# Kernel optimization log

Measured on AMD Instinct MI355X. Metric: run time of the kernel, lower is better.

## Reference

```python
"""One inference step of a chunk-causal hybrid streaming encoder (DEPTH layers).

Per layer (sandwich RMSNorm around every sub-layer):
  h = x + 1/2 * post(SwiGLU_1(pre(x)))                      macaron half-step FFN
  u = pre(h); one combined projection u @ w_in -> q/k/v of two head groups:
      A: chunk-band attention, 8 heads x 64, each frame reads its own chunk and the
         previous 8 chunks, learned per-head bias on clipped relative distance
      B: differential attention, 4 heads (q/k halves 2x64, v 128), ALiBi, chunk-causal
  gates = sigmoid(u @ w_gate + b_gate) (one D_MODEL gate per branch)
  h = h + post((g_A * (y_A @ w_br_a) + g_B * (y_B @ w_br_b)) @ w_out)
  h = h + post(MemCrossAttn(pre(h), mem K/V))              4 heads over 256 memory tokens
  y = h + 1/2 * post(SwiGLU_2(pre(h)))                      macaron half-step FFN

Inputs:
  x_prompt (BATCH, SEQ, D_MODEL)              first SEQ frames of new streams, positions 0..SEQ-1
  x_sample (DEC_BATCH, DEC_SEQ, D_MODEL)      next frames, positions PAST_LEN..PAST_LEN+DEC_SEQ-1
  cache_a_k/v (DEPTH, DEC_BATCH, min(A_WINDOW, PAST_LEN), A_HEADS, A_HEAD_DIM)  band buffer of mixer A
  cache_b_k  (DEPTH, DEC_BATCH, PAST_LEN, B_HEADS, 2, B_HEAD_DIM)               mixer B keys (two halves)
  cache_b_v  (DEPTH, DEC_BATCH, PAST_LEN, B_HEADS, B_VDIM)                      mixer B values
  cache_mem_k/v (DEPTH, DEC_BATCH, M_TOKENS, M_HEADS, M_HEAD_DIM)               memory keys / values
  mem_prompt (BATCH, M_TOKENS, D_MODEL)       memory tokens of the prompt group
  weights with a leading DEPTH axis.

Returns (y_prompt, y_sample,
  a_k_prompt, a_v_prompt   (DEPTH, BATCH, min(A_WINDOW, SEQ), A_HEADS, A_HEAD_DIM)
  b_k_prompt               (DEPTH, BATCH, SEQ, B_HEADS, 2, B_HEAD_DIM)
  b_v_prompt               (DEPTH, BATCH, SEQ, B_HEADS, B_VDIM)
  mem_k_prompt, mem_v_prompt (DEPTH, BATCH, M_TOKENS, M_HEADS, M_HEAD_DIM)
  a_k_sample, a_v_sample   (DEPTH, DEC_BATCH, min(A_WINDOW, PAST_LEN), A_HEADS, A_HEAD_DIM)  updated band buffer
  b_k_sample               (DEPTH, DEC_BATCH, DEC_SEQ, B_HEADS, 2, B_HEAD_DIM)               new rows
  b_v_sample               (DEPTH, DEC_BATCH, DEC_SEQ, B_HEADS, B_VDIM)                      new rows)
"""
import math
import jax, jax.numpy as jnp
from jax import lax
import numpy as np

D_MODEL = 1024
BATCH = 2
SEQ = 16384
DEPTH = 1
DEC_BATCH = 32
DEC_SEQ = 16
PAST_LEN = 4096

CHUNK = 64
A_HEADS = 8
A_HEAD_DIM = 64
A_WIDTH = A_HEADS * A_HEAD_DIM
A_PREV_CHUNKS = 8
A_WINDOW = (A_PREV_CHUNKS + 1) * CHUNK
A_REL_MAX = 2 * CHUNK
B_HEADS = 4
B_HEAD_DIM = 64
B_VDIM = 2 * B_HEAD_DIM
B_WIDTH = B_HEADS * B_VDIM
M_TOKENS = 256
M_HEADS = 4
M_HEAD_DIM = D_MODEL // M_HEADS
D_FF = 2816
N_BRANCH = 2
IN_COLS = 3 * A_WIDTH + 3 * B_WIDTH
IN_SPLITS = [A_WIDTH, 2 * A_WIDTH, 3 * A_WIDTH, 3 * A_WIDTH + B_WIDTH, 3 * A_WIDTH + 2 * B_WIDTH]
Q_BLOCK = 128
N_NORMS = 9
NORM_EPS = 1e-6
NEG_INF = -1e30


def rmsnorm(x, g):
    x32 = x.astype(jnp.float32)
    y = x32 * lax.rsqrt(jnp.mean(x32 * x32, axis=-1, keepdims=True) + NORM_EPS)
    return (y * g.astype(jnp.float32)).astype(x.dtype)


def swiglu(x, w_up, w_down):
    gate, up = jnp.split(x @ w_up, 2, axis=-1)
    return (jax.nn.silu(gate) * up) @ w_down


def alibi_slopes():
    return jnp.asarray(2.0 ** (-8.0 * np.arange(1, B_HEADS + 1) / B_HEADS), dtype=jnp.float32)


def band_attend(q, k, v, pos_q, pos_k, rel_bias):
    cq = pos_q[:, None] // CHUNK
    ck = pos_k[None, :] // CHUNK
    ok = (pos_k[None, :] >= 0) & (ck <= cq) & (ck >= cq - A_PREV_CHUNKS)
    rel = jnp.clip(pos_q[:, None] - pos_k[None, :], -A_REL_MAX, A_REL_MAX) + A_REL_MAX
    bias = rel_bias.astype(jnp.float32)[:, rel]
    s = jnp.einsum('nqhd,nkhd->nhqk', q, k).astype(jnp.float32) * (A_HEAD_DIM ** -0.5) + bias
    p = jax.nn.softmax(jnp.where(ok, s, NEG_INF), axis=-1).astype(v.dtype)
    return jnp.einsum('nhqk,nkhd->nqhd', p, v)


def band_attn_prompt(q, k, v, rel_bias):
    n, s_len = q.shape[:2]
    nc = s_len // CHUNK
    pad = A_PREV_CHUNKS * CHUNK
    kp = jnp.pad(k, ((0, 0), (pad, 0), (0, 0), (0, 0)))
    vp = jnp.pad(v, ((0, 0), (pad, 0), (0, 0), (0, 0)))
    qc = q.reshape(n, nc, CHUNK, A_HEADS, A_HEAD_DIM).swapaxes(0, 1)

    def one_chunk(args):
        c, qi = args
        kb = lax.dynamic_slice_in_dim(kp, c * CHUNK, A_WINDOW, axis=1)
        vb = lax.dynamic_slice_in_dim(vp, c * CHUNK, A_WINDOW, axis=1)
        pos_q = c * CHUNK + jnp.arange(CHUNK, dtype=jnp.int32)
        pos_k = (c - A_PREV_CHUNKS) * CHUNK + jnp.arange(A_WINDOW, dtype=jnp.int32)
        return band_attend(qi, kb, vb, pos_q, pos_k, rel_bias)

    o = lax.map(one_chunk, (jnp.arange(nc, dtype=jnp.int32), qc))
    return o.swapaxes(0, 1).reshape(n, s_len, A_HEADS, A_HEAD_DIM)


def diff_attend(q, k, v, pos_q, pos_k, lam, subln_g, lam_init):
    ok = (pos_k[None, :] // CHUNK) <= (pos_q[:, None] // CHUNK)
    dist = jnp.abs(pos_q[:, None] - pos_k[None, :]).astype(jnp.float32)
    bias = -alibi_slopes()[:, None, None] * dist
    s = jnp.einsum('nqhcd,nkhcd->nhcqk', q, k).astype(jnp.float32) * (B_HEAD_DIM ** -0.5) + bias[:, None]
    p = jax.nn.softmax(jnp.where(ok, s, NEG_INF), axis=-1)
    w = (p[:, :, 0] - lam * p[:, :, 1]).astype(v.dtype)
    o = jnp.einsum('nhqk,nkhe->nqhe', w, v)
    return rmsnorm(o, subln_g) * (1.0 - lam_init)


def diff_attn_prompt(q, k, v, lam, subln_g, lam_init):
    n, s_len = q.shape[:2]
    nb = s_len // Q_BLOCK
    pos_k = jnp.arange(s_len, dtype=jnp.int32)
    qb = q.reshape(n, nb, Q_BLOCK, B_HEADS, 2, B_HEAD_DIM).swapaxes(0, 1)

    def one_block(args):
        i, qi = args
        pos_q = i * Q_BLOCK + jnp.arange(Q_BLOCK, dtype=jnp.int32)
        return diff_attend(qi, k, v, pos_q, pos_k, lam, subln_g, lam_init)

    o = lax.map(one_block, (jnp.arange(nb, dtype=jnp.int32), qb))
    return o.swapaxes(0, 1).reshape(n, s_len, B_HEADS, B_VDIM)


def mem_kv(mem, g, w_mkv):
    n, m, _ = mem.shape
    k, v = jnp.split(rmsnorm(mem, g) @ w_mkv, 2, axis=-1)
    return k.reshape(n, m, M_HEADS, M_HEAD_DIM), v.reshape(n, m, M_HEADS, M_HEAD_DIM)


def mem_attend(xn, mk, mv, w_mq, w_mo):
    n, t, _ = xn.shape
    q = (xn @ w_mq).reshape(n, t, M_HEADS, M_HEAD_DIM)
    s = jnp.einsum('nqhd,nkhd->nhqk', q, mk).astype(jnp.float32) * (M_HEAD_DIM ** -0.5)
    p = jax.nn.softmax(s, axis=-1).astype(mv.dtype)
    o = jnp.einsum('nhqk,nkhd->nqhd', p, mv).reshape(n, t, D_MODEL)
    return o @ w_mo


def pre_mixer(x, g, up1, down1, w_in, w_gate, b_gate):
    h = x + 0.5 * rmsnorm(swiglu(rmsnorm(x, g[0]), up1, down1), g[1])
    u = rmsnorm(h, g[2])
    n, t, _ = u.shape
    qa, ka, va, qb, kb, vb = jnp.split(u @ w_in, IN_SPLITS, axis=-1)
    qa = qa.reshape(n, t, A_HEADS, A_HEAD_DIM)
    ka = ka.reshape(n, t, A_HEADS, A_HEAD_DIM)
    va = va.reshape(n, t, A_HEADS, A_HEAD_DIM)
    qb = qb.reshape(n, t, B_HEADS, 2, B_HEAD_DIM)
    kb = kb.reshape(n, t, B_HEADS, 2, B_HEAD_DIM)
    vb = vb.reshape(n, t, B_HEADS, B_VDIM)
    gates = jax.nn.sigmoid((u @ w_gate + b_gate).astype(jnp.float32)).astype(u.dtype)
    gates = gates.reshape(n, t, N_BRANCH, D_MODEL)
    return h, gates, qa, ka, va, qb, kb, vb


def post_mixer(h, ya, yb, gates, mk, mv, g, w_br_a, w_br_b, w_out, w_mq, w_mo, up2, down2):
    n, t, _ = h.shape
    merged = (gates[:, :, 0] * (ya.reshape(n, t, A_WIDTH) @ w_br_a)
              + gates[:, :, 1] * (yb.reshape(n, t, B_WIDTH) @ w_br_b))
    h = h + rmsnorm(merged @ w_out, g[3])
    h = h + rmsnorm(mem_attend(rmsnorm(h, g[4]), mk, mv, w_mq, w_mo), g[5])
    return h + 0.5 * rmsnorm(swiglu(rmsnorm(h, g[7]), up2, down2), g[8])


def _normal(k, shape, scale):
    return jax.random.normal(k, shape, jnp.float32) * scale


def setup_inputs(seed: int = 0) -> dict:
    key = jax.random.key(seed)
    ks = jax.random.split(key, 32)
    la = min(A_WINDOW, PAST_LEN)
    d_in = D_MODEL ** -0.5
    return {
        'x_prompt': _normal(ks[0], (BATCH, SEQ, D_MODEL), 1.0),
        'x_sample': _normal(ks[1], (DEC_BATCH, DEC_SEQ, D_MODEL), 1.0),
        'cache_a_k': _normal(ks[2], (DEPTH, DEC_BATCH, la, A_HEADS, A_HEAD_DIM), 1.0),
        'cache_a_v': _normal(ks[3], (DEPTH, DEC_BATCH, la, A_HEADS, A_HEAD_DIM), 1.0),
        'cache_b_k': _normal(ks[4], (DEPTH, DEC_BATCH, PAST_LEN, B_HEADS, 2, B_HEAD_DIM), 1.0),
        'cache_b_v': _normal(ks[5], (DEPTH, DEC_BATCH, PAST_LEN, B_HEADS, B_VDIM), 1.0),
        'cache_mem_k': _normal(ks[6], (DEPTH, DEC_BATCH, M_TOKENS, M_HEADS, M_HEAD_DIM), 1.0),
        'cache_mem_v': _normal(ks[7], (DEPTH, DEC_BATCH, M_TOKENS, M_HEADS, M_HEAD_DIM), 1.0),
        'mem_prompt': _normal(ks[8], (BATCH, M_TOKENS, D_MODEL), 1.0),
        'w_in': _normal(ks[9], (DEPTH, D_MODEL, IN_COLS), d_in),
        'w_gate': _normal(ks[10], (DEPTH, D_MODEL, N_BRANCH * D_MODEL), d_in),
        'b_gate': _normal(ks[11], (DEPTH, N_BRANCH * D_MODEL), 0.1),
        'rel_bias': _normal(ks[12], (DEPTH, A_HEADS, 2 * A_REL_MAX + 1), 0.5),
        'lam_qk': _normal(ks[13], (DEPTH, 4, B_HEAD_DIM), 0.1),
        'subln_g': 1.0 + _normal(ks[14], (DEPTH, B_VDIM), 0.05),
        'w_br_a': _normal(ks[15], (DEPTH, A_WIDTH, D_MODEL), A_WIDTH ** -0.5),
        'w_br_b': _normal(ks[16], (DEPTH, B_WIDTH, D_MODEL), B_WIDTH ** -0.5),
        'w_out': _normal(ks[17], (DEPTH, D_MODEL, D_MODEL), d_in),
        'w_mq': _normal(ks[18], (DEPTH, D_MODEL, D_MODEL), d_in),
        'w_mkv': _normal(ks[19], (DEPTH, D_MODEL, 2 * D_MODEL), d_in),
        'w_mo': _normal(ks[20], (DEPTH, D_MODEL, D_MODEL), d_in),
        'norm_g': 1.0 + _normal(ks[21], (DEPTH, N_NORMS, D_MODEL), 0.05),
        'ffn1_up': _normal(ks[22], (DEPTH, D_MODEL, 2 * D_FF), d_in),
        'ffn1_down': _normal(ks[23], (DEPTH, D_FF, D_MODEL), D_FF ** -0.5),
        'ffn2_up': _normal(ks[24], (DEPTH, D_MODEL, 2 * D_FF), d_in),
        'ffn2_down': _normal(ks[25], (DEPTH, D_FF, D_MODEL), D_FF ** -0.5),
    }


def reference(x_prompt, x_sample, cache_a_k, cache_a_v, cache_b_k, cache_b_v, cache_mem_k, cache_mem_v,
              mem_prompt, w_in, w_gate, b_gate, rel_bias, lam_qk, subln_g, w_br_a, w_br_b, w_out,
              w_mq, w_mkv, w_mo, norm_g, ffn1_up, ffn1_down, ffn2_up, ffn2_down):
    s_len = x_prompt.shape[1]
    t_len = x_sample.shape[1]
    past = cache_b_k.shape[2]
    l_a = cache_a_k.shape[2]
    keep_a = min(A_WINDOW, s_len)
    pos_q_s = past + jnp.arange(t_len, dtype=jnp.int32)
    pos_k_sa = jnp.concatenate([past - l_a + jnp.arange(l_a, dtype=jnp.int32), pos_q_s])
    pos_k_sb = jnp.arange(past + t_len, dtype=jnp.int32)

    xp, xs = x_prompt, x_sample
    ak_p, av_p, bk_p, bv_p, mk_p, mv_p = [], [], [], [], [], []
    ak_s, av_s, bk_s, bv_s = [], [], [], []
    for l in range(DEPTH):
        g = norm_g[l]
        lam_init = 0.8 - 0.6 * math.exp(-0.3 * l)
        lq = lam_qk[l].astype(jnp.float32)
        lam = jnp.exp(jnp.sum(lq[0] * lq[1])) - jnp.exp(jnp.sum(lq[2] * lq[3])) + lam_init

        h, gates, qa, ka, va, qb, kb, vb = pre_mixer(xp, g, ffn1_up[l], ffn1_down[l], w_in[l], w_gate[l], b_gate[l])
        ya = band_attn_prompt(qa, ka, va, rel_bias[l])
        yb = diff_attn_prompt(qb, kb, vb, lam, subln_g[l], lam_init)
        mk, mv = mem_kv(mem_prompt, g[6], w_mkv[l])
        xp = post_mixer(h, ya, yb, gates, mk, mv, g, w_br_a[l], w_br_b[l], w_out[l], w_mq[l], w_mo[l],
                        ffn2_up[l], ffn2_down[l])
        ak_p.append(ka[:, s_len - keep_a:])
        av_p.append(va[:, s_len - keep_a:])
        bk_p.append(kb)
        bv_p.append(vb)
        mk_p.append(mk)
        mv_p.append(mv)

        h, gates, qa, ka, va, qb, kb, vb = pre_mixer(xs, g, ffn1_up[l], ffn1_down[l], w_in[l], w_gate[l], b_gate[l])
        ka_all = jnp.concatenate([cache_a_k[l], ka], axis=1)
        va_all = jnp.concatenate([cache_a_v[l], va], axis=1)
        ya = band_attend(qa, ka_all, va_all, pos_q_s, pos_k_sa, rel_bias[l])
        kb_all = jnp.concatenate([cache_b_k[l], kb], axis=1)
        vb_all = jnp.concatenate([cache_b_v[l], vb], axis=1)
        yb = diff_attend(qb, kb_all, vb_all, pos_q_s, pos_k_sb, lam, subln_g[l], lam_init)
        xs = post_mixer(h, ya, yb, gates, cache_mem_k[l], cache_mem_v[l], g, w_br_a[l], w_br_b[l], w_out[l],
                        w_mq[l], w_mo[l], ffn2_up[l], ffn2_down[l])
        ak_s.append(ka_all[:, ka_all.shape[1] - l_a:])
        av_s.append(va_all[:, va_all.shape[1] - l_a:])
        bk_s.append(kb)
        bv_s.append(vb)

    return (xp, xs,
            jnp.stack(ak_p), jnp.stack(av_p), jnp.stack(bk_p), jnp.stack(bv_p), jnp.stack(mk_p), jnp.stack(mv_p),
            jnp.stack(ak_s), jnp.stack(av_s), jnp.stack(bk_s), jnp.stack(bv_s))
```

## Files before the change

kernel.hip:

```cpp
#include <hip/hip_runtime.h>
#include <hip/hip_cooperative_groups.h>
#include <cstdio>
#include <cstdint>
namespace cg = cooperative_groups;
#ifndef MK_MULTI
#define MK_MULTI 0
#endif
namespace pg8 {
#define PG8_LAS __attribute__((address_space(3)))
typedef unsigned short bf16_t;
typedef short bf16x8 __attribute__((ext_vector_type(8)));
typedef float f32x4 __attribute__((ext_vector_type(4)));
typedef unsigned u32x4 __attribute__((ext_vector_type(4)));
constexpr int BM = 256, BK = 64, HALF = 128, HTB = HALF * BK * 2  , STAGE_BYTES = 8 * HTB, NXCD = 8, WGM = 8;

__host__ __device__ __forceinline__ int lds_byte(int r, int c) { const int st = (r >> 4) * 2 + (c >> 5), rr = r & 15, cc = c & 31, ob = rr * 64 + cc * 2; return st * 1024 + (ob ^ (((ob >> 9) & 1) << 5)); }
__host__ __device__ __forceinline__ void stage_rc(int b, int& R, int& C) { const int st = b / 1024, sb = b % 1024, swz = sb ^ (((sb >> 9) & 1) << 5); R = (st >> 1) * 16 + swz / 64; C = (st & 1) * 32 + (swz % 64) / 2; }
__host__ __device__ __forceinline__ int perm32(int rho) { const int n = rho >> 4, i = rho & 15; return 8 * (i >> 2) + 4 * n + (i & 3); }

struct Unit { int pm, pn; };
struct Gemm { const bf16_t* A; const bf16_t* Bt; int M, N, K; };

struct StaticOrder {
    int nM, nN, nwg, G, c;
    __host__ __device__ void init(int M, int N, int G_, int c_) { nM = M / BM; nN = N / BM; nwg = nM * nN; G = G_; c = c_; }
    __host__ __device__ bool next(int i, Unit& u) const {
        const long L = (long)i * G + c; if (L >= nwg) return false;
        int wgid = (int)L; { const int q = nwg / NXCD, r = nwg % NXCD, xcd = wgid % NXCD, off = wgid / NXCD; wgid = (xcd < r ? xcd * (q + 1) : r * (q + 1) + (xcd - r) * q) + off; }
        const int nig = WGM * nN, gid = wgid / nig, fm = gid * WGM, gsz = (nM - fm) < WGM ? (nM - fm) : WGM;
        u.pm = fm + ((wgid % nig) % gsz); u.pn = (wgid % nig) / gsz; return true;
    }
    __device__ __forceinline__ void a_ready(const Unit&) const {}
    __device__ __forceinline__ void done(const Unit&) const {}
};

__device__ __forceinline__ unsigned cvt_pk_bf16(float lo, float hi) { unsigned r; asm volatile("v_cvt_pk_bf16_f32 %0, %1, %2" : "=v"(r) : "v"(lo), "v"(hi)); return r; }
typedef float f32x2 __attribute__((ext_vector_type(2)));
template <class Epi, class Sched, bool ALIGN_EPI = false, bool SP2 = false>
__device__ __forceinline__ void gemm_phase(PG8_LAS unsigned char* lds, const Gemm g, const Sched& S, const Epi& E) {
    const int tid = threadIdx.x, wid = __builtin_amdgcn_readfirstlane(tid >> 6), lane = tid & 63, wr = wid >> 2, wc = wid & 3, fr = lane & 15, fq = lane >> 4;
    const int K = g.K, nt = K / BK;
    unsigned voffA[2], voffB[2];
#pragma unroll
    for (int i = 0; i < 2; ++i) { int R, C; stage_rc(tid * 16 + i * 8192, R, C); const int Rb = Epi::PERM ? ((R & ~31) + perm32(R & 31)) : R;
        voffA[i] = (unsigned)(R * K + C) * 2u; voffB[i] = (unsigned)(Rb * K + C) * 2u; }
    const size_t kstep = (size_t)(BK * 2);
    const size_t hstep = (size_t)HALF * K * 2;
    const size_t tstep = 2 * hstep;
    const unsigned ldsw = (unsigned)wid * 1024u;
    const int aoff = lds_byte(wr * 64 + fr, fq * 8), boff = lds_byte(wc * 32 + fr, fq * 8);
#define PG8_SA(b, h) (((b) * 2 + (h)) * HTB)
#define PG8_SB(b, h) ((4 + (b) * 2 + (h)) * HTB)
#define PG8_STAGE(bufoff, gbase, voff) do { _Pragma("unroll") for (int _i = 0; _i < 2; ++_i) \
        __builtin_amdgcn_global_load_lds((const unsigned*)((const char*)(gbase) + (voff)[_i]), (PG8_LAS unsigned*)(lds + (bufoff) + ldsw + _i * 8192), 16, 0, 0); } while (0)
#define PG8_LDA(dst, b, h) do { _Pragma("unroll") for (int m = 0; m < 4; ++m) _Pragma("unroll") for (int k = 0; k < 2; ++k) dst[m][k] = *(const PG8_LAS bf16x8*)(lds + PG8_SA(b, h) + aoff + m * 2048 + k * 1024); } while (0)
#define PG8_LDB(dst, b, h) do { _Pragma("unroll") for (int n = 0; n < 2; ++n) _Pragma("unroll") for (int k = 0; k < 2; ++k) dst[n][k] = *(const PG8_LAS bf16x8*)(lds + PG8_SB(b, h) + boff + n * 2048 + k * 1024); } while (0)
#define PG8_MMA(ai, bj, At, Bt) do { __builtin_amdgcn_s_setprio(1); _Pragma("unroll") for (int m = 0; m < 4; ++m) _Pragma("unroll") for (int n = 0; n < 2; ++n) _Pragma("unroll") for (int k = 0; k < 2; ++k) \
        acc[ai][bj][m][n] = __builtin_amdgcn_mfma_f32_16x16x32_bf16(Bt[n][k], At[m][k], acc[ai][bj][m][n], 0, 0, 0); __builtin_amdgcn_s_setprio(0); } while (0)
#define PG8_WAIT_V(n) asm volatile("s_waitcnt vmcnt(" #n ")" ::: "memory")
#define PG8_WAIT_L(n) asm volatile("s_waitcnt lgkmcnt(" #n ")" ::: "memory")
#define PG8_BAR __builtin_amdgcn_s_barrier()
#define PG8_SCHED __builtin_amdgcn_sched_barrier(0)
    Unit cur, nxt; int ui = 0;
    if (!S.next(0, cur)) return;
    f32x4 acc[2][2][4][2];
#pragma unroll
    for (int a = 0; a < 2; ++a)
#pragma unroll
        for (int b = 0; b < 2; ++b)
#pragma unroll
            for (int m = 0; m < 4; ++m)
#pragma unroll
                for (int n = 0; n < 2; ++n) acc[a][b][m][n] = (f32x4){0.f, 0.f, 0.f, 0.f};
    bf16x8 At[4][2], B0[2][2], B1[2][2];
    const char* cA = (const char*)g.A + (size_t)cur.pm * tstep; const char* cB = (const char*)g.Bt + (size_t)cur.pn * tstep;
    S.a_ready(cur);
    if constexpr (SP2) {
        PG8_STAGE(PG8_SB(0, 0), cB, voffB); PG8_STAGE(PG8_SB(0, 1), cB + hstep, voffB); PG8_STAGE(PG8_SA(0, 0), cA, voffA); PG8_STAGE(PG8_SA(0, 1), cA + hstep, voffA);
        if (wr == 1) PG8_BAR;
        PG8_WAIT_V(2); PG8_BAR;
        PG8_STAGE(PG8_SB(1, 0), cB + kstep, voffB); PG8_STAGE(PG8_SA(1, 0), cA + kstep, voffA); PG8_STAGE(PG8_SB(1, 1), cB + hstep + kstep, voffB);
        PG8_WAIT_V(6); PG8_BAR;
    } else {
        PG8_STAGE(PG8_SB(0, 0), cB, voffB); PG8_STAGE(PG8_SA(0, 0), cA, voffA); PG8_STAGE(PG8_SB(0, 1), cB + hstep, voffB); PG8_STAGE(PG8_SA(0, 1), cA + hstep, voffA);
        if (wr == 1) PG8_BAR;
        PG8_WAIT_V(4); PG8_BAR;
        PG8_STAGE(PG8_SB(1, 0), cB + kstep, voffB); PG8_STAGE(PG8_SA(1, 0), cA + kstep, voffA); PG8_STAGE(PG8_SB(1, 1), cB + hstep + kstep, voffB);
        PG8_WAIT_V(6); PG8_BAR;
    }
    for (;;) {
        const bool has_next = S.next(ui + 1, nxt);
        const char* nA = has_next ? (const char*)g.A + (size_t)nxt.pm * tstep : cA; const char* nB = has_next ? (const char*)g.Bt + (size_t)nxt.pn * tstep : cB;
        for (int t = 0; t < nt; t += 2) {
            const bool last = (t == nt - 2);
            const char* a1 = cA + (size_t)(t + 1) * kstep;
            const char* a2 = last ? nA : cA + (size_t)(t + 2) * kstep; const char* b2 = last ? nB : cB + (size_t)(t + 2) * kstep;
            const char* a3 = a2 + kstep; const char* b3 = b2 + kstep;
            if (last && has_next) S.a_ready(nxt);
            if constexpr (SP2) {
            PG8_LDB(B0, 0, 0); PG8_LDB(B1, 0, 1); PG8_SCHED; PG8_LDA(At, 0, 0); PG8_STAGE(PG8_SA(1, 1), a1 + hstep, voffA);
            PG8_WAIT_V(8); PG8_WAIT_L(0); PG8_BAR; PG8_MMA(0, 0, At, B0); PG8_MMA(0, 1, At, B1); PG8_BAR; PG8_SCHED;
            PG8_LDA(At, 0, 1); PG8_STAGE(PG8_SB(0, 0), b2, voffB); PG8_STAGE(PG8_SB(0, 1), b2 + hstep, voffB); PG8_STAGE(PG8_SA(0, 0), a2, voffA);
            PG8_WAIT_V(8); PG8_WAIT_L(0); PG8_BAR; PG8_MMA(1, 0, At, B0); PG8_MMA(1, 1, At, B1); PG8_BAR; PG8_SCHED;
            PG8_LDB(B0, 1, 0); PG8_LDB(B1, 1, 1); PG8_SCHED; PG8_LDA(At, 1, 0); PG8_STAGE(PG8_SA(0, 1), a2 + hstep, voffA);
            PG8_WAIT_V(8); PG8_WAIT_L(0); PG8_BAR; PG8_MMA(0, 0, At, B0); PG8_MMA(0, 1, At, B1); PG8_BAR; PG8_SCHED;
            PG8_LDA(At, 1, 1); PG8_STAGE(PG8_SB(1, 0), b3, voffB); PG8_STAGE(PG8_SB(1, 1), b3 + hstep, voffB); PG8_STAGE(PG8_SA(1, 0), a3, voffA);
            PG8_WAIT_V(8); PG8_WAIT_L(0); PG8_BAR; PG8_MMA(1, 0, At, B0); PG8_MMA(1, 1, At, B1); PG8_BAR; PG8_SCHED;
            } else {
            PG8_LDB(B0, 0, 0); PG8_SCHED; PG8_LDA(At, 0, 0); PG8_STAGE(PG8_SA(1, 1), a1 + hstep, voffA);
            PG8_WAIT_L(8); PG8_BAR; PG8_WAIT_L(0); PG8_MMA(0, 0, At, B0); PG8_BAR; PG8_SCHED;
            PG8_LDB(B1, 0, 1); PG8_STAGE(PG8_SB(0, 0), b2, voffB);
            PG8_BAR; PG8_WAIT_L(0); PG8_MMA(0, 1, At, B1); PG8_BAR;
            PG8_LDA(At, 0, 1); PG8_STAGE(PG8_SA(0, 0), a2, voffA);
            PG8_BAR; PG8_WAIT_L(0); PG8_MMA(1, 0, At, B0); PG8_BAR; PG8_SCHED;
            PG8_STAGE(PG8_SB(0, 1), b2 + hstep, voffB);
            PG8_WAIT_V(6); PG8_BAR; PG8_MMA(1, 1, At, B1); PG8_BAR;
            PG8_LDB(B0, 1, 0); PG8_SCHED; PG8_LDA(At, 1, 0); PG8_STAGE(PG8_SA(0, 1), a2 + hstep, voffA);
            PG8_WAIT_L(8); PG8_BAR; PG8_WAIT_L(0); PG8_MMA(0, 0, At, B0); PG8_BAR; PG8_SCHED;
            PG8_LDB(B1, 1, 1); PG8_STAGE(PG8_SB(1, 0), b3, voffB);
            PG8_BAR; PG8_WAIT_L(0); PG8_MMA(0, 1, At, B1); PG8_BAR;
            PG8_LDA(At, 1, 1); PG8_STAGE(PG8_SA(1, 0), a3, voffA);
            PG8_BAR; PG8_WAIT_L(0); PG8_MMA(1, 0, At, B0); PG8_BAR; PG8_SCHED;
            PG8_STAGE(PG8_SB(1, 1), b3 + hstep, voffB);
            PG8_WAIT_V(6); PG8_BAR; PG8_MMA(1, 1, At, B1); PG8_BAR;
            }
        }
        if constexpr (ALIGN_EPI) { if (wr == 0) PG8_BAR; }
        if constexpr (!Epi::AFTER_DRAIN) { E(acc, cur, wr, wc, fr, fq); S.done(cur); }
        if (!has_next) break;
#pragma unroll
        for (int a = 0; a < 2; ++a)
#pragma unroll
            for (int b = 0; b < 2; ++b)
#pragma unroll
                for (int m = 0; m < 4; ++m)
#pragma unroll
                    for (int n = 0; n < 2; ++n) acc[a][b][m][n] = (f32x4){0.f, 0.f, 0.f, 0.f};
        cur = nxt; cA = nA; cB = nB; ++ui;
        if constexpr (ALIGN_EPI) { if (wr == 1) PG8_BAR; }
    }
    PG8_WAIT_V(0);
    if constexpr (!ALIGN_EPI) { if (wr == 0) PG8_BAR; }
    PG8_BAR;
    if constexpr (Epi::AFTER_DRAIN) { E.fused(acc, cur, wr, wc, fr, fq, lds, wid, lane); S.done(cur); }
#undef PG8_SA
#undef PG8_SB
#undef PG8_STAGE
#undef PG8_LDA
#undef PG8_LDB
#undef PG8_MMA
#undef PG8_WAIT_V
#undef PG8_WAIT_L
#undef PG8_BAR
#undef PG8_SCHED
}
}

#define LAS __attribute__((address_space(3)))
typedef unsigned short bf16_t;
typedef short bf16x8 __attribute__((ext_vector_type(8)));
typedef short s16x4 __attribute__((ext_vector_type(4)));
typedef float f32x4 __attribute__((ext_vector_type(4)));
typedef float f32x16 __attribute__((ext_vector_type(16)));
typedef unsigned u32x4 __attribute__((ext_vector_type(4)));
typedef unsigned u32x2 __attribute__((ext_vector_type(2)));
typedef float f32x2_t __attribute__((ext_vector_type(2))); typedef __bf16 bf16x2_t __attribute__((ext_vector_type(2)));
__device__ __forceinline__ unsigned cvt_pk_bf16(float lo, float hi) { f32x2_t v = {lo, hi}; bf16x2_t b = __builtin_convertvector(v, bf16x2_t); return __builtin_bit_cast(unsigned, b); }

constexpr int DM = 1024, SEQ = 16384, NB = 2, DB = 32, DS = 16, PAST = 4096, LA = 576;
constexpr int MP = NB * SEQ, MS = DB * DS, MT = MP + MS;
constexpr int DFF = 2816, NUP = 2 * DFF, NIN = 3072, NGATE = 2048, NING = NIN + NGATE, MEMT = 256;
constexpr float EPS = 1e-6f, LOG2E = 1.4426950408889634f;
static_assert(MT % 256 == 0, "rows");

constexpr size_t O_YP = 0, O_YS = O_YP + (size_t)MP * DM, O_AKP = O_YS + (size_t)MS * DM, O_AVP = O_AKP + (size_t)NB * LA * 512,
    O_BKP = O_AVP + (size_t)NB * LA * 512, O_BVP = O_BKP + (size_t)MP * 512, O_MKP = O_BVP + (size_t)MP * 512, O_MVP = O_MKP + (size_t)NB * MEMT * DM,
    O_AKS = O_MVP + (size_t)NB * MEMT * DM, O_AVS = O_AKS + (size_t)DB * LA * 512, O_BKS = O_AVS + (size_t)DB * LA * 512, O_BVS = O_BKS + (size_t)MS * 512,
    O_END = O_BVS + (size_t)MS * 512;

constexpr size_t MiB = 1u << 20;
constexpr size_t WS_CTL = 0;
constexpr size_t WS_UP1 = 1 * MiB, WS_DN1 = WS_UP1 + 11 * MiB, WS_ING = WS_DN1 + 6 * MiB, WS_BRA = WS_ING + 10 * MiB, WS_BRB = WS_BRA + 1 * MiB,
    WS_OUT = WS_BRB + 1 * MiB, WS_MQ = WS_OUT + 2 * MiB, WS_MKV = WS_MQ + 2 * MiB, WS_MO = WS_MKV + 4 * MiB, WS_UP2 = WS_MO + 2 * MiB, WS_DN2 = WS_UP2 + 11 * MiB,
    WS_MKB = WS_DN2 + 6 * MiB, WS_MEMN = WS_MKB + 2 * MiB, WS_XN = WS_MEMN + 1 * MiB, WS_ACT = WS_XN + 65 * MiB, WS_DF = WS_ACT + 179 * MiB,
    WS_H = WS_DF + 130 * MiB, WS_QKV = WS_H + 130 * MiB, WS_GATES = WS_QKV + 195 * MiB, WS_YA = WS_GATES + 130 * MiB, WS_YB = WS_YA + 33 * MiB, WS_MKS = WS_YB + 33 * MiB, WS_END = WS_MKS + 32 * MiB;
static_assert(WS_END <= 1024 * MiB, "workspace map");

constexpr int LDS_BYTES = 147456;
constexpr int LDS_QW = 140 * 1024;

struct Args { const float* in[26]; float* out; unsigned char* ws; int ph_lo, ph_hi; };

__device__ __forceinline__ float bf_lo(unsigned u) { return __uint_as_float(u << 16); }
__device__ __forceinline__ float bf_hi(unsigned u) { return __uint_as_float(u & 0xffff0000u); }
__device__ __forceinline__ float wave_sum(float v) {
#pragma unroll
    for (int o = 1; o < 64; o <<= 1) v += __shfl_xor(v, o);
    return v;
}
__device__ __forceinline__ u32x4 pack8(const float* v) {
    u32x4 w; w.x = cvt_pk_bf16(v[0], v[1]); w.y = cvt_pk_bf16(v[2], v[3]); w.z = cvt_pk_bf16(v[4], v[5]); w.w = cvt_pk_bf16(v[6], v[7]); return w;
}

#define EPI_ROWS_BEGIN _Pragma("unroll") for (int ai = 0; ai < 2; ++ai) _Pragma("unroll") for (int m = 0; m < 4; ++m) { const int row = u.pm * 256 + ai * 128 + wr * 64 + m * 16 + fr;
#define EPI_ROWS_END }
#define EPI_V8(bj) float v[8]; { const f32x4 a0 = acc[ai][bj][m][0], a1 = acc[ai][bj][m][1]; v[0] = a0[0]; v[1] = a0[1]; v[2] = a0[2]; v[3] = a0[3]; v[4] = a1[0]; v[5] = a1[1]; v[6] = a1[2]; v[7] = a1[3]; }
typedef const f32x4 (&AccRef)[2][2][4][2];

struct EpiSwiglu {
    static constexpr bool PERM = true, AFTER_DRAIN = false; bf16_t* O;
    __device__ __forceinline__ void operator()(AccRef acc, const pg8::Unit& u, int wr, int wc, int fr, int fq) const {
        const int col = u.pn * 128 + wc * 32 + 8 * fq;
        EPI_ROWS_BEGIN
            float o[8];
#pragma unroll
            for (int n = 0; n < 2; ++n)
#pragma unroll
                for (int i = 0; i < 4; ++i) { const float g = acc[ai][0][m][n][i], up = acc[ai][1][m][n][i];
                    const float sg = g * __builtin_amdgcn_rcpf(1.0f + __builtin_amdgcn_exp2f(-g * LOG2E)); o[n * 4 + i] = sg * up; }
            *(u32x4*)(O + (size_t)row * DFF + col) = pack8(o);
        EPI_ROWS_END
    }
};
struct EpiF32 {
    static constexpr bool PERM = true, AFTER_DRAIN = false; float* O; int ldc;
    __device__ __forceinline__ void operator()(AccRef acc, const pg8::Unit& u, int wr, int wc, int fr, int fq) const {
        EPI_ROWS_BEGIN
#pragma unroll
            for (int bj = 0; bj < 2; ++bj) { float* p = O + (size_t)row * ldc + u.pn * 256 + bj * 128 + wc * 32 + 8 * fq;
                *(f32x4*)p = acc[ai][bj][m][0]; *(f32x4*)(p + 4) = acc[ai][bj][m][1]; }
        EPI_ROWS_END
    }
};
struct EpiBf16 {
    static constexpr bool PERM = true, AFTER_DRAIN = false; bf16_t* O; int ldc;
    __device__ __forceinline__ void operator()(AccRef acc, const pg8::Unit& u, int wr, int wc, int fr, int fq) const {
        EPI_ROWS_BEGIN
#pragma unroll
            for (int bj = 0; bj < 2; ++bj) { EPI_V8(bj); *(u32x4*)(O + (size_t)row * ldc + u.pn * 256 + bj * 128 + wc * 32 + 8 * fq) = pack8(v); }
        EPI_ROWS_END
    }
};
struct EpiBrA {
    static constexpr bool PERM = true, AFTER_DRAIN = false; const bf16_t* G; float* T;
    __device__ __forceinline__ void operator()(AccRef acc, const pg8::Unit& u, int wr, int wc, int fr, int fq) const {
        EPI_ROWS_BEGIN
#pragma unroll
            for (int bj = 0; bj < 2; ++bj) { const int col = u.pn * 256 + bj * 128 + wc * 32 + 8 * fq; EPI_V8(bj);
                const u32x4 g = *(const u32x4*)(G + (size_t)row * NGATE + col);
                f32x4 o0, o1; o0[0] = v[0] * bf_lo(g.x); o0[1] = v[1] * bf_hi(g.x); o0[2] = v[2] * bf_lo(g.y); o0[3] = v[3] * bf_hi(g.y);
                o1[0] = v[4] * bf_lo(g.z); o1[1] = v[5] * bf_hi(g.z); o1[2] = v[6] * bf_lo(g.w); o1[3] = v[7] * bf_hi(g.w);
                float* p = T + (size_t)row * DM + col; *(f32x4*)p = o0; *(f32x4*)(p + 4) = o1; }
        EPI_ROWS_END
    }
};
struct EpiBrB {
    static constexpr bool PERM = true, AFTER_DRAIN = false; const bf16_t* G; const float* T; bf16_t* O;
    __device__ __forceinline__ void operator()(AccRef acc, const pg8::Unit& u, int wr, int wc, int fr, int fq) const {
        EPI_ROWS_BEGIN
#pragma unroll
            for (int bj = 0; bj < 2; ++bj) { const int col = u.pn * 256 + bj * 128 + wc * 32 + 8 * fq; EPI_V8(bj);
                const u32x4 g = *(const u32x4*)(G + (size_t)row * NGATE + DM + col);
                const float* p = T + (size_t)row * DM + col; const f32x4 t0 = *(const f32x4*)p, t1 = *(const f32x4*)(p + 4);
                float o[8]; o[0] = t0[0] + v[0] * bf_lo(g.x); o[1] = t0[1] + v[1] * bf_hi(g.x); o[2] = t0[2] + v[2] * bf_lo(g.y); o[3] = t0[3] + v[3] * bf_hi(g.y);
                o[4] = t1[0] + v[4] * bf_lo(g.z); o[5] = t1[1] + v[5] * bf_hi(g.z); o[6] = t1[2] + v[6] * bf_lo(g.w); o[7] = t1[3] + v[7] * bf_hi(g.w);
                *(u32x4*)(O + (size_t)row * DM + col) = pack8(o); }
        EPI_ROWS_END
    }
};
struct EpiMemKV {
    static constexpr bool PERM = true, AFTER_DRAIN = false; float* out; bf16_t* MKB;
    __device__ __forceinline__ void operator()(AccRef acc, const pg8::Unit& u, int wr, int wc, int fr, int fq) const {
        EPI_ROWS_BEGIN
#pragma unroll
            for (int bj = 0; bj < 2; ++bj) { const int col = u.pn * 256 + bj * 128 + wc * 32 + 8 * fq; EPI_V8(bj);
                float* p = out + (col < DM ? O_MKP + (size_t)row * DM + col : O_MVP + (size_t)row * DM + (col - DM));
                *(f32x4*)p = acc[ai][bj][m][0]; *(f32x4*)(p + 4) = acc[ai][bj][m][1];
                *(u32x4*)(MKB + (size_t)row * 2048 + col) = pack8(v); }
        EPI_ROWS_END
    }
};
struct EpiInGate {
    static constexpr bool PERM = true, AFTER_DRAIN = false; bf16_t* QKV; bf16_t* G; const float* bg; float* out;
    __device__ __forceinline__ void operator()(AccRef acc, const pg8::Unit& u, int wr, int wc, int fr, int fq) const {
        const int region = u.pn >> 1;
        EPI_ROWS_BEGIN
            const bool samp = row >= MP;
#pragma unroll
            for (int bj = 0; bj < 2; ++bj) { const int col = u.pn * 256 + bj * 128 + wc * 32 + 8 * fq; EPI_V8(bj);
                if (u.pn < 12) {
                    *(u32x4*)(QKV + (size_t)row * NIN + col) = pack8(v);
                    const int cc = col - region * 512; float* p = nullptr;
                    if (region == 1 || region == 2) {
                        if (!samp) { const int n = row >> 14, t = row & (SEQ - 1); if (t >= SEQ - LA) p = out + (region == 1 ? O_AKP : O_AVP) + ((size_t)(n * LA + t - (SEQ - LA)) * 512 + cc); }
                        else { const int rs = row - MP, n = rs >> 4, t = rs & 15; p = out + (region == 1 ? O_AKS : O_AVS) + ((size_t)(n * LA + (LA - DS) + t) * 512 + cc); }
                    } else if (region == 4 || region == 5) {
                        p = samp ? out + (region == 4 ? O_BKS : O_BVS) + ((size_t)(row - MP) * 512 + cc) : out + (region == 4 ? O_BKP : O_BVP) + ((size_t)row * 512 + cc);
                    }
                    if (p) { *(f32x4*)p = acc[ai][bj][m][0]; *(f32x4*)(p + 4) = acc[ai][bj][m][1]; }
                } else {
                    const int gc = col - NIN; const f32x4 b0 = *(const f32x4*)(bg + gc), b1 = *(const f32x4*)(bg + gc + 4);
                    float o[8];
#pragma unroll
                    for (int i = 0; i < 8; ++i) { const float z = v[i] + (i < 4 ? b0[i & 3] : b1[i & 3]); o[i] = __builtin_amdgcn_rcpf(1.0f + __builtin_amdgcn_exp2f(-z * LOG2E)); }
                    *(u32x4*)(G + (size_t)row * NGATE + gc) = pack8(o);
                }
            }
        EPI_ROWS_END
    }
};

__device__ __forceinline__ unsigned f2bf(float f) { unsigned u = __builtin_bit_cast(unsigned, f); return (u + 0x7fffu + ((u >> 16) & 1u)) >> 16; }
__device__ __forceinline__ unsigned pk2(float lo, float hi) { return f2bf(lo) | (f2bf(hi) << 16); }
__device__ __forceinline__ int up_row(int n) { return n < DFF ? ((n >> 7) << 8) + (n & 127) : ((((n - DFF) >> 7) << 8) + 128 + ((n - DFF) & 127)); }
template <bool UP> __device__ __forceinline__ void transpose_item(const float* W, int K, int N, bf16_t* WT, int row_off, LAS float* scr, int item, int lane) {
    const int nblk = N / 32, kb = item / nblk, nb = item % nblk, k0 = 64 * kb, n0 = 32 * nb;
#pragma unroll 8
    for (int i = 0; i < 32; ++i) { const int kk = 2 * i + (lane >> 5); scr[kk * 33 + (lane & 31)] = W[(size_t)(k0 + kk) * N + n0 + (lane & 31)]; }
    asm volatile("s_waitcnt lgkmcnt(0)" ::: "memory");
    const int c = lane & 7;
    const int r0 = UP ? up_row(n0) : row_off + n0;
#pragma unroll
    for (int j = 0; j < 4; ++j) { const int n = (lane >> 3) + 8 * j; const LAS float* s = scr + (8 * c) * 33 + n;
        u32x4 o; o.x = pk2(s[0 * 33], s[1 * 33]); o.y = pk2(s[2 * 33], s[3 * 33]); o.z = pk2(s[4 * 33], s[5 * 33]); o.w = pk2(s[6 * 33], s[7 * 33]);
        *(u32x4*)(WT + (size_t)(r0 + n) * K + k0 + 8 * c) = o; }
    asm volatile("s_waitcnt lgkmcnt(0)" ::: "memory");
}
__device__ __forceinline__ void rms_row_to_bf16(const float* xrow, const float* g, bf16_t* orow, int lane) {
    const f32x4* xr = (const f32x4*)xrow + lane; const f32x4* gr = (const f32x4*)g + lane;
    f32x4 v[4]; float s = 0.f;
#pragma unroll
    for (int j = 0; j < 4; ++j) { v[j] = xr[64 * j]; s += (v[j].x * v[j].x + v[j].y * v[j].y) + (v[j].z * v[j].z + v[j].w * v[j].w); }
    const float rstd = 1.0f / sqrtf(wave_sum(s) * (1.f / DM) + EPS);
    u32x2* o8 = (u32x2*)orow + lane;
#pragma unroll
    for (int j = 0; j < 4; ++j) { const f32x4 gg = gr[64 * j]; u32x2 w; w.x = cvt_pk_bf16(v[j].x * rstd * gg.x, v[j].y * rstd * gg.y); w.y = cvt_pk_bf16(v[j].z * rstd * gg.z, v[j].w * rstd * gg.w); o8[64 * j] = w; }
}
template <bool FINAL> __device__ __forceinline__ void res_row(const float* base, const float* d, const float* gres, float coef, float* outp, const float* gnorm, bf16_t* xn, int lane) {
    const f32x4* br = (const f32x4*)base + lane; const f32x4* dr = (const f32x4*)d + lane; const f32x4* gr = (const f32x4*)gres + lane;
    f32x4 dv[4], hv[4]; float s = 0.f;
#pragma unroll
    for (int j = 0; j < 4; ++j) { dv[j] = dr[64 * j]; hv[j] = br[64 * j]; s += (dv[j].x * dv[j].x + dv[j].y * dv[j].y) + (dv[j].z * dv[j].z + dv[j].w * dv[j].w); }
    const float rs = coef / sqrtf(wave_sum(s) * (1.f / DM) + EPS);
    float s2 = 0.f;
#pragma unroll
    for (int j = 0; j < 4; ++j) { const f32x4 gg = gr[64 * j]; hv[j] = hv[j] + dv[j] * gg * rs; s2 += (hv[j].x * hv[j].x + hv[j].y * hv[j].y) + (hv[j].z * hv[j].z + hv[j].w * hv[j].w);
        ((f32x4*)outp + lane)[64 * j] = hv[j]; }
    if (!FINAL) {
        const float rstd = 1.0f / sqrtf(wave_sum(s2) * (1.f / DM) + EPS);
        const f32x4* gn = (const f32x4*)gnorm + lane; u32x2* o8 = (u32x2*)xn + lane;
#pragma unroll
        for (int j = 0; j < 4; ++j) { const f32x4 gg = gn[64 * j]; u32x2 w; w.x = cvt_pk_bf16(hv[j].x * rstd * gg.x, hv[j].y * rstd * gg.y); w.y = cvt_pk_bf16(hv[j].z * rstd * gg.z, hv[j].w * rstd * gg.w); o8[64 * j] = w; }
    }
}

struct AUnit {
    const bf16_t* Q; int ldq; int nq; int qpos0;
    const void* K0; const void* V0; int ld0; int nt0;
    const void* K1; const void* V1; int ld1; int n1;
    int kpos0, tb, te, nkeys, head;
    bf16_t* O; int ldo;
};
template <bool F32> struct Piece;
template <> struct Piece<true> { f32x4 a, b; };
template <> struct Piece<false> { u32x4 a; };
__device__ __forceinline__ void piece_load(Piece<true>& p, const void* base, size_t eoff) { const float* s = (const float*)base + eoff; p.a = *(const f32x4*)s; p.b = *(const f32x4*)(s + 4); }
__device__ __forceinline__ void piece_load(Piece<false>& p, const void* base, size_t eoff) { p.a = *(const u32x4*)((const bf16_t*)base + eoff); }
__device__ __forceinline__ u32x4 piece_bf16(const Piece<true>& p) { u32x4 w; w.x = cvt_pk_bf16(p.a[0], p.a[1]); w.y = cvt_pk_bf16(p.a[2], p.a[3]); w.z = cvt_pk_bf16(p.b[0], p.b[1]); w.w = cvt_pk_bf16(p.b[2], p.b[3]); return w; }
__device__ __forceinline__ u32x4 piece_bf16(const Piece<false>& p) { return p.a; }

template <int MODE, bool F32>
__device__ __forceinline__ void attn_unit(LAS unsigned char* lds, const AUnit& u, const float lam, const float* __restrict__ relb, const float* __restrict__ subg) {
    constexpr int DQK = (MODE == 2) ? 256 : 64, KW = (MODE == 2) ? 256 : 128, DV = (MODE == 0) ? 64 : 128, VW = (MODE == 2) ? 256 : 128;
    constexpr int KSTRB = KW * 2 + 16, VSTRB = 136, VOFFB = 64 * KSTRB;
    constexpr int NKP = KW / 64, NVP = VW / 64, NDB = DV / 32;
    constexpr float SCL = ((MODE == 2) ? 0.0625f : 0.125f) * LOG2E;
    const int tid = threadIdx.x, lane = tid & 63, wid = __builtin_amdgcn_readfirstlane(tid >> 6), r32 = lane & 31, hi = lane >> 5;
    const int qg = wid >> 1, s = wid & 1;
    const int koff = (KW == 2 * DQK) ? s * DQK : 0, voff = (VW == 2 * DV) ? s * DV : 0;
    const bool active = (qg * 32 < u.nq);
    const int qrow = qg * 32 + r32, qrow_c = qrow < u.nq ? qrow : u.nq - 1;
    const bf16_t* qp = u.Q + (size_t)qrow_c * u.ldq + ((MODE == 2) ? 0 : s * 64) + hi * 8;
    bf16x8 qf[4];
    if (MODE != 2) {
#pragma unroll
        for (int d0 = 0; d0 < 4; ++d0) qf[d0] = *(const bf16x8*)(qp + d0 * 16);
    }
    const int pq = u.qpos0 + qrow;
    const int cq = (u.qpos0 + qg * 32) >> 6;
    float slope2 = 0.f; if (MODE == 1) slope2 = __builtin_amdgcn_exp2f(-2.0f * (float)(u.head + 1)) * LOG2E;
    const float* rb = relb + (size_t)(u.head + s) * 257;
    float m_run = -1e30f, l_run = 0.f;
    f32x16 o[NDB];
#pragma unroll
    for (int db = 0; db < NDB; ++db)
#pragma unroll
        for (int r = 0; r < 16; ++r) o[db][r] = 0.f;
    Piece<F32> kr[NKP], vr[NVP];
#define ATT_LOAD(t) do { const int t_ = (t); const bool s0_ = t_ < u.nt0; const void* kb_ = s0_ ? u.K0 : u.K1; const void* vb_ = s0_ ? u.V0 : u.V1; const int ld_ = s0_ ? u.ld0 : u.ld1; \
        const int rb_ = s0_ ? 64 * t_ : 64 * (t_ - u.nt0); const int lim_ = s0_ ? 0x7fffffff : u.n1 - 1; \
        _Pragma("unroll") for (int i_ = 0; i_ < NKP; ++i_) { const int p_ = tid + 512 * i_; int row_ = rb_ + p_ / (KW / 8); row_ = row_ < lim_ ? row_ : lim_; piece_load(kr[i_], kb_, (size_t)row_ * ld_ + (p_ % (KW / 8)) * 8); } \
        _Pragma("unroll") for (int i_ = 0; i_ < NVP; ++i_) { const int w_ = (tid >> 6) + 8 * i_; int row_ = rb_ + 16 * (w_ & 3) + (lane & 15); row_ = row_ < lim_ ? row_ : lim_; piece_load(vr[i_], vb_, (size_t)row_ * ld_ + (4 * (w_ >> 2) + (lane >> 4)) * 8); } } while (0)
    if (u.tb < u.te) ATT_LOAD(u.tb);
    for (int t = u.tb; t < u.te; ++t) {
        __syncthreads();
#pragma unroll
        for (int i = 0; i < NKP; ++i) { const int p = tid + 512 * i; *(LAS u32x4*)(lds + (p / (KW / 8)) * KSTRB + (p % (KW / 8)) * 16) = piece_bf16(kr[i]); }
#pragma unroll
        for (int i = 0; i < NVP; ++i) { const int w = (tid >> 6) + 8 * i; const int row = 16 * (w & 3) + (lane & 15), c8 = 4 * (w >> 2) + (lane >> 4); const u32x4 b = piece_bf16(vr[i]);
            LAS bf16_t* vp = (LAS bf16_t*)(lds + VOFFB + (c8 * 8) * VSTRB) + row;
            vp[0 * (VSTRB / 2)] = (bf16_t)(b.x & 0xffffu); vp[1 * (VSTRB / 2)] = (bf16_t)(b.x >> 16); vp[2 * (VSTRB / 2)] = (bf16_t)(b.y & 0xffffu); vp[3 * (VSTRB / 2)] = (bf16_t)(b.y >> 16);
            vp[4 * (VSTRB / 2)] = (bf16_t)(b.z & 0xffffu); vp[5 * (VSTRB / 2)] = (bf16_t)(b.z >> 16); vp[6 * (VSTRB / 2)] = (bf16_t)(b.w & 0xffffu); vp[7 * (VSTRB / 2)] = (bf16_t)(b.w >> 16); }
        __syncthreads();
        if (t + 1 < u.te) ATT_LOAD(t + 1);
        const int ck = (u.kpos0 + 64 * t) >> 6;
        bool vis = active;
        if (MODE == 0) vis = vis && (ck <= cq) && (ck >= cq - 8);
        if (MODE == 1) vis = vis && (ck <= cq);
        if (vis) {
            f32x16 sA, sB;
#pragma unroll
            for (int r = 0; r < 16; ++r) { sA[r] = 0.f; sB[r] = 0.f; }
            if (MODE != 2) {
#pragma unroll
                for (int d0 = 0; d0 < 4; ++d0) {
                    const bf16x8 ka = *(const LAS bf16x8*)(lds + r32 * KSTRB + (koff + d0 * 16 + hi * 8) * 2);
                    const bf16x8 kb = *(const LAS bf16x8*)(lds + (32 + r32) * KSTRB + (koff + d0 * 16 + hi * 8) * 2);
                    sA = __builtin_amdgcn_mfma_f32_32x32x16_bf16(ka, qf[d0], sA, 0, 0, 0);
                    sB = __builtin_amdgcn_mfma_f32_32x32x16_bf16(kb, qf[d0], sB, 0, 0, 0);
                }
            } else {
#pragma unroll 4
                for (int d0 = 0; d0 < 16; ++d0) {
                    const bf16x8 q = *(const bf16x8*)(qp + d0 * 16);
                    const bf16x8 ka = *(const LAS bf16x8*)(lds + r32 * KSTRB + (koff + d0 * 16 + hi * 8) * 2);
                    const bf16x8 kb = *(const LAS bf16x8*)(lds + (32 + r32) * KSTRB + (koff + d0 * 16 + hi * 8) * 2);
                    sA = __builtin_amdgcn_mfma_f32_32x32x16_bf16(ka, q, sA, 0, 0, 0);
                    sB = __builtin_amdgcn_mfma_f32_32x32x16_bf16(kb, q, sB, 0, 0, 0);
                }
            }
            const int rel0 = pq - (u.kpos0 + 64 * t) - 4 * hi;
            if (MODE == 1) { const float bf = (float)rel0;
#pragma unroll
                for (int r = 0; r < 16; ++r) { const float c = (float)((r & 3) + 8 * (r >> 2));
                    sA[r] = sA[r] * SCL - slope2 * __builtin_fabsf(bf - c); sB[r] = sB[r] * SCL - slope2 * __builtin_fabsf(bf - c - 32.0f); }
            } else if (MODE == 0) {
                const int wmin = (u.qpos0 + qg * 32) - (u.kpos0 + 64 * t + 63);
                if (wmin >= 128) { const float cb = rb[256] * LOG2E;
#pragma unroll
                    for (int r = 0; r < 16; ++r) { sA[r] = sA[r] * SCL + cb; sB[r] = sB[r] * SCL + cb; }
                } else {
#pragma unroll
                    for (int r = 0; r < 16; ++r) { const int c = (r & 3) + 8 * (r >> 2);
                        int ra = rel0 - c, rbb = rel0 - c - 32; ra = ra < -128 ? -128 : (ra > 128 ? 128 : ra); rbb = rbb < -128 ? -128 : (rbb > 128 ? 128 : rbb);
                        sA[r] = sA[r] * SCL + rb[ra + 128] * LOG2E; sB[r] = sB[r] * SCL + rb[rbb + 128] * LOG2E; }
                }
            } else {
#pragma unroll
                for (int r = 0; r < 16; ++r) { sA[r] *= SCL; sB[r] *= SCL; }
            }
            if (64 * (t + 1) > u.nkeys) {
                const int k0 = 64 * t + 4 * hi;
#pragma unroll
                for (int r = 0; r < 16; ++r) { const int c = (r & 3) + 8 * (r >> 2); if (k0 + c >= u.nkeys) sA[r] = -INFINITY; if (k0 + c + 32 >= u.nkeys) sB[r] = -INFINITY; }
            }
            float mx = fmaxf(sA[0], sB[0]);
#pragma unroll
            for (int r = 1; r < 16; ++r) mx = fmaxf(mx, fmaxf(sA[r], sB[r]));
            mx = fmaxf(mx, __shfl_xor(mx, 32));
            const float m_new = fmaxf(m_run, mx);
            const float alpha = __builtin_amdgcn_exp2f(m_run - m_new);
            m_run = m_new;
            float rs = 0.f;
#pragma unroll
            for (int r = 0; r < 16; ++r) { sA[r] = __builtin_amdgcn_exp2f(sA[r] - m_new); sB[r] = __builtin_amdgcn_exp2f(sB[r] - m_new); rs += sA[r] + sB[r]; }
            l_run = l_run * alpha + rs;
#pragma unroll
            for (int db = 0; db < NDB; ++db)
#pragma unroll
                for (int r = 0; r < 16; ++r) o[db][r] *= alpha;
            u32x4 pa0, pa1, pb0, pb1;
            pa0.x = cvt_pk_bf16(sA[0], sA[1]); pa0.y = cvt_pk_bf16(sA[2], sA[3]); pa0.z = cvt_pk_bf16(sA[4], sA[5]); pa0.w = cvt_pk_bf16(sA[6], sA[7]);
            pa1.x = cvt_pk_bf16(sA[8], sA[9]); pa1.y = cvt_pk_bf16(sA[10], sA[11]); pa1.z = cvt_pk_bf16(sA[12], sA[13]); pa1.w = cvt_pk_bf16(sA[14], sA[15]);
            pb0.x = cvt_pk_bf16(sB[0], sB[1]); pb0.y = cvt_pk_bf16(sB[2], sB[3]); pb0.z = cvt_pk_bf16(sB[4], sB[5]); pb0.w = cvt_pk_bf16(sB[6], sB[7]);
            pb1.x = cvt_pk_bf16(sB[8], sB[9]); pb1.y = cvt_pk_bf16(sB[10], sB[11]); pb1.z = cvt_pk_bf16(sB[12], sB[13]); pb1.w = cvt_pk_bf16(sB[14], sB[15]);
#pragma unroll
            for (int db = 0; db < NDB; ++db) {
                const LAS unsigned char* vrow = lds + VOFFB + (voff + db * 32 + r32) * VSTRB + hi * 8;
#define ATT_VF(base) ({ const s16x4 lo_ = *(const LAS s16x4*)(vrow + (base) * 2), hi_ = *(const LAS s16x4*)(vrow + ((base) + 8) * 2); (bf16x8){lo_[0], lo_[1], lo_[2], lo_[3], hi_[0], hi_[1], hi_[2], hi_[3]}; })
                o[db] = __builtin_amdgcn_mfma_f32_32x32x16_bf16(ATT_VF(0), __builtin_bit_cast(bf16x8, pa0), o[db], 0, 0, 0);
                o[db] = __builtin_amdgcn_mfma_f32_32x32x16_bf16(ATT_VF(16), __builtin_bit_cast(bf16x8, pa1), o[db], 0, 0, 0);
                o[db] = __builtin_amdgcn_mfma_f32_32x32x16_bf16(ATT_VF(32), __builtin_bit_cast(bf16x8, pb0), o[db], 0, 0, 0);
                o[db] = __builtin_amdgcn_mfma_f32_32x32x16_bf16(ATT_VF(48), __builtin_bit_cast(bf16x8, pb1), o[db], 0, 0, 0);
#undef ATT_VF
            }
        }
    }
#undef ATT_LOAD
    const float l_tot = l_run + __shfl_xor(l_run, 32);
    const float linv = 1.0f / l_tot;
    if (MODE != 1) {
        if (active && qrow < u.nq) {
            bf16_t* op = u.O + (size_t)qrow * u.ldo + ((MODE == 0) ? s * 64 : s * 128) + 4 * hi;
#pragma unroll
            for (int db = 0; db < NDB; ++db)
#pragma unroll
                for (int g = 0; g < 4; ++g) { u32x2 w; w.x = cvt_pk_bf16(o[db][4 * g] * linv, o[db][4 * g + 1] * linv); w.y = cvt_pk_bf16(o[db][4 * g + 2] * linv, o[db][4 * g + 3] * linv);
                    *(u32x2*)(op + db * 32 + 8 * g) = w; }
        }
    } else {
        __syncthreads();
        LAS float* X = (LAS float*)lds + (size_t)qg * 64 * 64 + lane;
        if (s == 1 && active) {
#pragma unroll
            for (int db = 0; db < NDB; ++db)
#pragma unroll
                for (int r = 0; r < 16; ++r) X[(db * 16 + r) * 64] = o[db][r] * linv;
        }
        __syncthreads();
        if (s == 0 && active) {
            float ss = 0.f;
#pragma unroll
            for (int db = 0; db < NDB; ++db)
#pragma unroll
                for (int r = 0; r < 16; ++r) { const float v = o[db][r] * linv - lam * X[(db * 16 + r) * 64]; o[db][r] = v; ss += v * v; }
            ss += __shfl_xor(ss, 32);
            const float rstd = 0.8f / sqrtf(ss * (1.0f / 128.0f) + EPS);
            if (qrow < u.nq) {
                bf16_t* op = u.O + (size_t)qrow * u.ldo + 4 * hi;
#pragma unroll
                for (int db = 0; db < NDB; ++db)
#pragma unroll
                    for (int g = 0; g < 4; ++g) { const f32x4 sg = *(const f32x4*)(subg + db * 32 + 8 * g + 4 * hi);
                        u32x2 w; w.x = cvt_pk_bf16(o[db][4 * g] * rstd * sg[0], o[db][4 * g + 1] * rstd * sg[1]); w.y = cvt_pk_bf16(o[db][4 * g + 2] * rstd * sg[2], o[db][4 * g + 3] * rstd * sg[3]);
                        *(u32x2*)(op + db * 32 + 8 * g) = w; }
            }
        }
    }
}

__global__ void __launch_bounds__(512, 2) fwd_kernel(Args args) {
    extern __shared__ __attribute__((aligned(16))) unsigned char lds_raw[];
    LAS unsigned char* lds = (LAS unsigned char*)lds_raw;
    cg::grid_group grid = cg::this_grid();
    const int tid = threadIdx.x, lane = tid & 63, wave = __builtin_amdgcn_readfirstlane(tid >> 6);
    const int G = gridDim.x, bx = blockIdx.x;
    const int gw = bx * 8 + wave, NGW = G * 8;
    unsigned char* ws = args.ws; float* out = args.out;
    unsigned* ctl = (unsigned*)(ws + WS_CTL);
    const float* x_p = args.in[0]; const float* x_s = args.in[1];
    const float* cak = args.in[2]; const float* cav = args.in[3]; const float* cbk = args.in[4]; const float* cbv = args.in[5];
    const float* cmk = args.in[6]; const float* cmv = args.in[7]; const float* memp = args.in[8];
    const float* b_gate = args.in[11]; const float* rel_bias = args.in[12]; const float* lam_qk = args.in[13]; const float* subln = args.in[14];
    const float* ng = args.in[21];
    bf16_t* W_UP1 = (bf16_t*)(ws + WS_UP1); bf16_t* W_DN1 = (bf16_t*)(ws + WS_DN1); bf16_t* W_ING = (bf16_t*)(ws + WS_ING); bf16_t* W_BRA = (bf16_t*)(ws + WS_BRA);
    bf16_t* W_BRB = (bf16_t*)(ws + WS_BRB); bf16_t* W_OUT = (bf16_t*)(ws + WS_OUT); bf16_t* W_MQ = (bf16_t*)(ws + WS_MQ); bf16_t* W_MKV = (bf16_t*)(ws + WS_MKV);
    bf16_t* W_MO = (bf16_t*)(ws + WS_MO); bf16_t* W_UP2 = (bf16_t*)(ws + WS_UP2); bf16_t* W_DN2 = (bf16_t*)(ws + WS_DN2);
    bf16_t* MKB = (bf16_t*)(ws + WS_MKB); bf16_t* MEMN = (bf16_t*)(ws + WS_MEMN); bf16_t* XN = (bf16_t*)(ws + WS_XN); bf16_t* ACT = (bf16_t*)(ws + WS_ACT);
    float* DF = (float*)(ws + WS_DF); float* H = (float*)(ws + WS_H); bf16_t* QKV = (bf16_t*)(ws + WS_QKV); bf16_t* GATES = (bf16_t*)(ws + WS_GATES);
    bf16_t* YA = (bf16_t*)(ws + WS_YA); bf16_t* YB = (bf16_t*)(ws + WS_YB); bf16_t* MKS = (bf16_t*)(ws + WS_MKS);
    bf16_t* QM = QKV;
    bf16_t* OM = ACT;

    const int lo = args.ph_lo, hi_ph = args.ph_hi;
#ifndef PH_MASK
#define PH_MASK 0xffffffffu
#endif
#define IN(k) ((((PH_MASK) >> (k)) & 1u) && lo <= (k) && (k) < hi_ph)
#define SEAM(k) do { if (IN(k) && IN((k) + 1)) grid.sync(); } while (0)
#define GEMM_PHASE(EPI, e, Aptr, Bptr, Mrows, Ncols, Kdim, cidx) do { pg8::Gemm g_{(const pg8::bf16_t*)(Aptr), (const pg8::bf16_t*)(Bptr), (Mrows), (Ncols), (Kdim)}; pg8::StaticOrder S_; S_.init((Mrows), (Ncols), G, (cidx)); \
        pg8::gemm_phase<EPI, pg8::StaticOrder, true, true>(lds, g_, S_, e); } while (0)

    if (IN(0)) {
        if (bx == 0 && tid < 64) ctl[tid] = 0u;
        LAS float* scr = (LAS float*)(lds + wave * 16384);
        constexpr int I_UP = 16 * (NUP / 32), I_DN = (DFF / 64) * 32, I_IN = 16 * (NIN / 32), I_GT = 16 * (NGATE / 32), I_BR = 8 * 32, I_SQ = 16 * 32, I_MKV = 16 * 64;
        constexpr int NITEMS = 2 * I_UP + 2 * I_DN + I_IN + I_GT + 2 * I_BR + 3 * I_SQ + I_MKV;
        for (int it = gw; it < NITEMS; it += NGW) {
            int r = it;
            if (r < I_UP) { transpose_item<true>(args.in[22], DM, NUP, W_UP1, 0, scr, r, lane); continue; } r -= I_UP;
            if (r < I_UP) { transpose_item<true>(args.in[24], DM, NUP, W_UP2, 0, scr, r, lane); continue; } r -= I_UP;
            if (r < I_DN) { transpose_item<false>(args.in[23], DFF, DM, W_DN1, 0, scr, r, lane); continue; } r -= I_DN;
            if (r < I_DN) { transpose_item<false>(args.in[25], DFF, DM, W_DN2, 0, scr, r, lane); continue; } r -= I_DN;
            if (r < I_IN) { transpose_item<false>(args.in[9], DM, NIN, W_ING, 0, scr, r, lane); continue; } r -= I_IN;
            if (r < I_GT) { transpose_item<false>(args.in[10], DM, NGATE, W_ING, NIN, scr, r, lane); continue; } r -= I_GT;
            if (r < I_BR) { transpose_item<false>(args.in[15], 512, DM, W_BRA, 0, scr, r, lane); continue; } r -= I_BR;
            if (r < I_BR) { transpose_item<false>(args.in[16], 512, DM, W_BRB, 0, scr, r, lane); continue; } r -= I_BR;
            if (r < I_SQ) { transpose_item<false>(args.in[17], DM, DM, W_OUT, 0, scr, r, lane); continue; } r -= I_SQ;
            if (r < I_SQ) { transpose_item<false>(args.in[18], DM, DM, W_MQ, 0, scr, r, lane); continue; } r -= I_SQ;
            if (r < I_SQ) { transpose_item<false>(args.in[20], DM, DM, W_MO, 0, scr, r, lane); continue; } r -= I_SQ;
            transpose_item<false>(args.in[19], DM, 2 * DM, W_MKV, 0, scr, r, lane);
        }
        for (int m = gw; m < MT + NB * MEMT; m += NGW) {
            if (m < MP) rms_row_to_bf16(x_p + (size_t)m * DM, ng, XN + (size_t)m * DM, lane);
            else if (m < MT) rms_row_to_bf16(x_s + (size_t)(m - MP) * DM, ng, XN + (size_t)m * DM, lane);
            else rms_row_to_bf16(memp + (size_t)(m - MT) * DM, ng + 6 * DM, MEMN + (size_t)(m - MT) * DM, lane);
        }
        for (int r = gw; r < 2 * DB * MEMT; r += NGW) {
            const int which = r / (DB * MEMT), rr = r % (DB * MEMT);
            const f32x4* src = (const f32x4*)((which ? cmv : cmk) + (size_t)rr * DM) + lane; u32x2* dst = (u32x2*)(MKS + (size_t)rr * 2048 + which * DM) + lane;
#pragma unroll
            for (int j = 0; j < 4; ++j) { const f32x4 v = src[64 * j]; u32x2 w; w.x = cvt_pk_bf16(v.x, v.y); w.y = cvt_pk_bf16(v.z, v.w); dst[64 * j] = w; }
        }
        for (int r = gw; r < 2 * DB * (LA - DS); r += NGW) {
            const int which = r / (DB * (LA - DS)), rr = r % (DB * (LA - DS)), n = rr / (LA - DS), j = rr % (LA - DS);
            const f32x4* src = (const f32x4*)((which ? cav : cak) + ((size_t)n * LA + j + DS) * 512) + lane;
            f32x4* dst = (f32x4*)(out + (which ? O_AVS : O_AKS) + ((size_t)n * LA + j) * 512) + lane;
            dst[0] = src[0]; dst[64] = src[64];
        }
    }
    SEAM(0);
    if (IN(1)) {
        { EpiSwiglu e{ACT}; GEMM_PHASE(EpiSwiglu, e, XN, W_UP1, MT, NUP, DM, bx); }
        { EpiMemKV e{out, MKB}; GEMM_PHASE(EpiMemKV, e, MEMN, W_MKV, NB * MEMT, 2 * DM, DM, G - 1 - bx); }
    }
    SEAM(1);
    if (IN(2)) { EpiF32 e{DF, DM}; GEMM_PHASE(EpiF32, e, ACT, W_DN1, MT, DM, DFF, bx); }
    SEAM(2);
    if (IN(3)) {
        for (int m = gw; m < MT; m += NGW) res_row<false>(m < MP ? x_p + (size_t)m * DM : x_s + (size_t)(m - MP) * DM, DF + (size_t)m * DM, ng + 1 * DM, 0.5f, H + (size_t)m * DM, ng + 2 * DM, XN + (size_t)m * DM, lane);
    }
    SEAM(3);
    if (IN(4)) { EpiInGate e{QKV, GATES, b_gate, out}; GEMM_PHASE(EpiInGate, e, XN, W_ING, MT, NING, DM, bx); }
    SEAM(4);
    if (IN(5)) {
        float lam;
        { const float a = lam_qk[lane] * lam_qk[64 + lane], b = lam_qk[128 + lane] * lam_qk[192 + lane]; lam = expf(wave_sum(a)) - expf(wave_sum(b)) + 0.2f; }
        constexpr int N_SD = DB * 4, N_PD = NB * 4 * 128, N_PB = NB * 4 * 128, N_SB = DB * 4, N_ALL = N_SD + N_PD + N_PB + N_SB;
        volatile LAS unsigned* qw = (volatile LAS unsigned*)(lds + LDS_QW);
        for (;;) {
            __syncthreads();
            if (tid == 0) qw[0] = atomicAdd(&ctl[0], 1u);
            __syncthreads();
            int idx = (int)qw[0];
            if (idx >= N_ALL) break;
            AUnit u;
            if (idx < N_SD) {
                const int n = idx >> 2, h = idx & 3; const size_t row0 = MP + (size_t)n * DS;
                u.Q = QKV + row0 * NIN + 1536 + h * 128; u.ldq = NIN; u.nq = DS; u.qpos0 = PAST;
                u.K0 = cbk + (size_t)n * PAST * 512 + h * 128; u.V0 = cbv + (size_t)n * PAST * 512 + h * 128; u.ld0 = 512; u.nt0 = PAST / 64;
                u.K1 = out + O_BKS + (size_t)n * DS * 512 + h * 128; u.V1 = out + O_BVS + (size_t)n * DS * 512 + h * 128; u.ld1 = 512; u.n1 = DS;
                u.kpos0 = 0; u.tb = 0; u.te = PAST / 64 + 1; u.nkeys = PAST + DS; u.head = h; u.O = YB + row0 * 512 + h * 128; u.ldo = 512;
                attn_unit<1, true>(lds, u, lam, rel_bias, subln);
            } else if (idx < N_SD + N_PD) {
                const int j = idx - N_SD, qb = 127 - (j >> 3), n = (j >> 2) & 1, h = j & 3; const size_t row0 = (size_t)n * SEQ + 128 * qb;
                u.Q = QKV + row0 * NIN + 1536 + h * 128; u.ldq = NIN; u.nq = 128; u.qpos0 = 128 * qb;
                u.K0 = nullptr; u.V0 = nullptr; u.ld0 = 0; u.nt0 = 0;
                u.K1 = QKV + (size_t)n * SEQ * NIN + 2048 + h * 128; u.V1 = QKV + (size_t)n * SEQ * NIN + 2560 + h * 128; u.ld1 = NIN; u.n1 = 0x7fffffff;
                u.kpos0 = 0; u.tb = 0; u.te = 2 * qb + 2; u.nkeys = 0x7fffffff; u.head = h; u.O = YB + row0 * 512 + h * 128; u.ldo = 512;
                attn_unit<1, false>(lds, u, lam, rel_bias, subln);
            } else if (idx < N_SD + N_PD + N_PB) {
                const int j = idx - N_SD - N_PD, qb = 127 - (j >> 3), n = (j >> 2) & 1, hp = j & 3; const size_t row0 = (size_t)n * SEQ + 128 * qb;
                u.Q = QKV + row0 * NIN + hp * 128; u.ldq = NIN; u.nq = 128; u.qpos0 = 128 * qb;
                u.K0 = nullptr; u.V0 = nullptr; u.ld0 = 0; u.nt0 = 0;
                u.K1 = QKV + (size_t)n * SEQ * NIN + 512 + hp * 128; u.V1 = QKV + (size_t)n * SEQ * NIN + 1024 + hp * 128; u.ld1 = NIN; u.n1 = 0x7fffffff;
                u.kpos0 = 0; u.tb = (2 * qb - 8 > 0) ? 2 * qb - 8 : 0; u.te = 2 * qb + 2; u.nkeys = 0x7fffffff; u.head = 2 * hp; u.O = YA + row0 * 512 + hp * 128; u.ldo = 512;
                attn_unit<0, false>(lds, u, lam, rel_bias, subln);
            } else {
                const int j = idx - N_SD - N_PD - N_PB, n = j >> 2, hp = j & 3; const size_t row0 = MP + (size_t)n * DS;
                u.Q = QKV + row0 * NIN + hp * 128; u.ldq = NIN; u.nq = DS; u.qpos0 = PAST;
                u.K0 = cak + (size_t)n * LA * 512 + hp * 128; u.V0 = cav + (size_t)n * LA * 512 + hp * 128; u.ld0 = 512; u.nt0 = LA / 64;
                u.K1 = out + O_AKS + ((size_t)n * LA + (LA - DS)) * 512 + hp * 128; u.V1 = out + O_AVS + ((size_t)n * LA + (LA - DS)) * 512 + hp * 128; u.ld1 = 512; u.n1 = DS;
                u.kpos0 = PAST - LA; u.tb = 1; u.te = LA / 64 + 1; u.nkeys = LA + DS; u.head = 2 * hp; u.O = YA + row0 * 512 + hp * 128; u.ldo = 512;
                attn_unit<0, true>(lds, u, lam, rel_bias, subln);
            }
        }
    }
    SEAM(5);
    if (IN(6)) { EpiBrA e{GATES, DF}; GEMM_PHASE(EpiBrA, e, YA, W_BRA, MT, DM, 512, bx); }
    SEAM(6);
    if (IN(7)) { EpiBrB e{GATES, DF, XN}; GEMM_PHASE(EpiBrB, e, YB, W_BRB, MT, DM, 512, bx); }
    SEAM(7);
    if (IN(8)) { EpiF32 e{DF, DM}; GEMM_PHASE(EpiF32, e, XN, W_OUT, MT, DM, DM, bx); }
    SEAM(8);
    if (IN(9)) { for (int m = gw; m < MT; m += NGW) res_row<false>(H + (size_t)m * DM, DF + (size_t)m * DM, ng + 3 * DM, 1.0f, H + (size_t)m * DM, ng + 4 * DM, XN + (size_t)m * DM, lane); }
    SEAM(9);
    if (IN(10)) { EpiBf16 e{QM, DM}; GEMM_PHASE(EpiBf16, e, XN, W_MQ, MT, DM, DM, bx); }
    SEAM(10);
    if (IN(11)) {
        constexpr int N_S = DB * 4, N_P = NB * 4 * 128, N_ALL = N_S + N_P;
        volatile LAS unsigned* qw = (volatile LAS unsigned*)(lds + LDS_QW);
        for (;;) {
            __syncthreads();
            if (tid == 0) qw[0] = atomicAdd(&ctl[1], 1u);
            __syncthreads();
            int idx = (int)qw[0];
            if (idx >= N_ALL) break;
            AUnit u; u.qpos0 = 0; u.kpos0 = 0; u.tb = 0; u.te = MEMT / 64; u.nkeys = 0x7fffffff; u.ldq = DM; u.ldo = DM;
            if (idx < N_S) {
                const int n = idx >> 2, h = idx & 3; const size_t row0 = MP + (size_t)n * DS;
                u.Q = QM + row0 * DM + h * 256; u.nq = DS; u.head = h;
                u.K0 = nullptr; u.V0 = nullptr; u.ld0 = 0; u.nt0 = 0;
                u.K1 = MKS + (size_t)n * MEMT * 2048 + h * 256; u.V1 = MKS + (size_t)n * MEMT * 2048 + DM + h * 256; u.ld1 = 2048; u.n1 = 0x7fffffff; u.O = OM + row0 * DM + h * 256;
                attn_unit<2, false>(lds, u, 0.f, rel_bias, subln);
            } else {
                const int j = idx - N_S, qb = j >> 3, n = (j >> 2) & 1, h = j & 3; const size_t row0 = (size_t)n * SEQ + 128 * qb;
                u.Q = QM + row0 * DM + h * 256; u.nq = 128; u.head = h;
                u.K0 = nullptr; u.V0 = nullptr; u.ld0 = 0; u.nt0 = 0;
                u.K1 = MKB + (size_t)n * MEMT * 2048 + h * 256; u.V1 = MKB + (size_t)n * MEMT * 2048 + DM + h * 256; u.ld1 = 2048; u.n1 = 0x7fffffff; u.O = OM + row0 * DM + h * 256;
                attn_unit<2, false>(lds, u, 0.f, rel_bias, subln);
            }
        }
    }
    SEAM(11);
    if (IN(12)) { EpiF32 e{DF, DM}; GEMM_PHASE(EpiF32, e, OM, W_MO, MT, DM, DM, bx); }
    SEAM(12);
    if (IN(13)) { for (int m = gw; m < MT; m += NGW) res_row<false>(H + (size_t)m * DM, DF + (size_t)m * DM, ng + 5 * DM, 1.0f, H + (size_t)m * DM, ng + 7 * DM, XN + (size_t)m * DM, lane); }
    SEAM(13);
    if (IN(14)) { EpiSwiglu e{ACT}; GEMM_PHASE(EpiSwiglu, e, XN, W_UP2, MT, NUP, DM, bx); }
    SEAM(14);
    if (IN(15)) { EpiF32 e{DF, DM}; GEMM_PHASE(EpiF32, e, ACT, W_DN2, MT, DM, DFF, bx); }
    SEAM(15);
    if (IN(16)) { for (int m = gw; m < MT; m += NGW) res_row<true>(H + (size_t)m * DM, DF + (size_t)m * DM, ng + 8 * DM, 0.5f, out + O_YP + (size_t)m * DM, nullptr, nullptr, lane); }
#undef IN
#undef SEAM
#undef GEMM_PHASE
}
constexpr int N_PHASES = 17;

extern "C" void kernel_launch(void* const* d_in, const int* in_sizes, int n_in, void* d_out, int out_size, void* d_ws, size_t ws_size, hipStream_t stream) {
    static int grid = 0;
    if (grid == 0) {
        if (n_in != 26 || (size_t)out_size != O_END || ws_size < WS_END) { fprintf(stderr, "kernel_launch: unexpected shapes: n_in %d out %d (want %zu) ws %zu (want %zu)\n", n_in, out_size, (size_t)O_END, ws_size, (size_t)WS_END); grid = -1; return; }
        int dev = 0, cus = 0, per_cu = 0;
        hipGetDevice(&dev); hipDeviceGetAttribute(&cus, hipDeviceAttributeMultiprocessorCount, dev);
        if (hipFuncSetAttribute((const void*)fwd_kernel, hipFuncAttributeMaxDynamicSharedMemorySize, LDS_BYTES) != hipSuccess) { fprintf(stderr, "kernel_launch: hipFuncSetAttribute failed\n"); grid = -1; return; }
        if (hipOccupancyMaxActiveBlocksPerMultiprocessor(&per_cu, (const void*)fwd_kernel, 512, LDS_BYTES) != hipSuccess || per_cu < 1) { fprintf(stderr, "kernel_launch: occupancy query says %d\n", per_cu); per_cu = 1; }
        (void)hipGetLastError();
        grid = cus * 1;
        if (grid <= 0) grid = 256;
    }
    if (grid < 0) return;
    (void)hipMemsetAsync((char*)d_ws + WS_CTL, 0, 4096, stream);
    Args a{};
    for (int i = 0; i < 26; ++i) a.in[i] = (const float*)d_in[i];
    a.out = (float*)d_out; a.ws = (unsigned char*)d_ws;
#if MK_MULTI
    for (int p = 0; p < N_PHASES; ++p) { a.ph_lo = p; a.ph_hi = p + 1; hipLaunchKernelGGL(fwd_kernel, dim3(grid), dim3(512), LDS_BYTES, stream, a); }
#else
    a.ph_lo = 0; a.ph_hi = N_PHASES;
    void* kargs[] = {&a};
    hipError_t e = hipLaunchCooperativeKernel((const void*)fwd_kernel, dim3(grid), dim3(512), kargs, LDS_BYTES, stream);
    if (e != hipSuccess) fprintf(stderr, "kernel_launch: cooperative launch failed: %s (grid %d)\n", hipGetErrorString(e), grid);
#endif
}
```

Before: 4.963 ms.

## Double-buffer attention tiles, pre-transpose V, fold ALiBi into MFMA, lazy rescale

The attention mixer phase now keeps two LDS stages and walks key tiles in reverse order, so global loads for later tiles overlap compute on the current one. Prompt V for both mixers is written transposed by the input-projection epilogue, which turns the per-element LDS transpose into vector stores but makes that epilogue do scattered 2-byte global writes. Off-diagonal ALiBi tiles get their bias from an extra MFMA with augmented key/query vectors, and the online softmax skips the rescale unless the running max grows past a threshold. The work queue is also split into separate decode and prompt queues with new counters, and a REP5 repeat macro is added.

```diff
diff --git a/kernel.hip b/kernel.hip
--- a/kernel.hip
+++ b/kernel.hip
@@ -281,7 +281,7 @@
     }
 };
 struct EpiInGate {
-    static constexpr bool PERM = true, AFTER_DRAIN = false; bf16_t* QKV; bf16_t* G; const float* bg; float* out;
+    static constexpr bool PERM = true, AFTER_DRAIN = false; bf16_t* QKV; bf16_t* G; const float* bg; float* out; bf16_t* VTA; bf16_t* VTB;
     __device__ __forceinline__ void operator()(AccRef acc, const pg8::Unit& u, int wr, int wc, int fr, int fq) const {
         const int region = u.pn >> 1;
         EPI_ROWS_BEGIN
@@ -289,8 +289,11 @@
 #pragma unroll
             for (int bj = 0; bj < 2; ++bj) { const int col = u.pn * 256 + bj * 128 + wc * 32 + 8 * fq; EPI_V8(bj);
                 if (u.pn < 12) {
-                    *(u32x4*)(QKV + (size_t)row * NIN + col) = pack8(v);
                     const int cc = col - region * 512; float* p = nullptr;
+                    if (region != 2 && region != 5) *(u32x4*)(QKV + (size_t)row * NIN + col) = pack8(v);
+                    else if (!samp) { const u32x4 w8 = pack8(v); bf16_t* vt = (region == 2 ? VTA : VTB) + ((size_t)((row >> 14) * 512 + cc) * SEQ + (row & (SEQ - 1)));
+                        vt[0 * (size_t)SEQ] = (bf16_t)(w8.x & 0xffffu); vt[1 * (size_t)SEQ] = (bf16_t)(w8.x >> 16); vt[2 * (size_t)SEQ] = (bf16_t)(w8.y & 0xffffu); vt[3 * (size_t)SEQ] = (bf16_t)(w8.y >> 16);
+                        vt[4 * (size_t)SEQ] = (bf16_t)(w8.z & 0xffffu); vt[5 * (size_t)SEQ] = (bf16_t)(w8.z >> 16); vt[6 * (size_t)SEQ] = (bf16_t)(w8.w & 0xffffu); vt[7 * (size_t)SEQ] = (bf16_t)(w8.w >> 16); }
                     if (region == 1 || region == 2) {
                         if (!samp) { const int n = row >> 14, t = row & (SEQ - 1); if (t >= SEQ - LA) p = out + (region == 1 ? O_AKP : O_AVP) + ((size_t)(n * LA + t - (SEQ - LA)) * 512 + cc); }
                         else { const int rs = row - MP, n = rs >> 4, t = rs & 15; p = out + (region == 1 ? O_AKS : O_AVS) + ((size_t)(n * LA + (LA - DS) + t) * 512 + cc); }
@@ -357,7 +360,7 @@
 struct AUnit {
     const bf16_t* Q; int ldq; int nq; int qpos0;
     const void* K0; const void* V0; int ld0; int nt0;
-    const void* K1; const void* V1; int ld1; int n1;
+    const void* K1; const void* V1; int ld1; int n1; int ldv1;
     int kpos0, tb, te, nkeys, head;
     bf16_t* O; int ldo;
 };
@@ -371,10 +374,11 @@
 
 template <int MODE, bool F32>
 __device__ __forceinline__ void attn_unit(LAS unsigned char* lds, const AUnit& u, const float lam, const float* __restrict__ relb, const float* __restrict__ subg) {
+    constexpr bool VT = (MODE != 2) && !F32;
     constexpr int DQK = (MODE == 2) ? 256 : 64, KW = (MODE == 2) ? 256 : 128, DV = (MODE == 0) ? 64 : 128, VW = (MODE == 2) ? 256 : 128;
-    constexpr int KSTRB = KW * 2 + 16, VSTRB = 136, VOFFB = 64 * KSTRB;
+    constexpr int KSTRB = KW * 2 + 16, VSTRB = 136, VOFFB = 64 * KSTRB, STAGE = VOFFB + VW * VSTRB;
     constexpr int NKP = KW / 64, NVP = VW / 64, NDB = DV / 32;
-    constexpr float SCL = ((MODE == 2) ? 0.0625f : 0.125f) * LOG2E;
+    constexpr float SCL = ((MODE == 2) ? 0.0625f : 0.125f) * LOG2E, THR = 8.0f;
     const int tid = threadIdx.x, lane = tid & 63, wid = __builtin_amdgcn_readfirstlane(tid >> 6), r32 = lane & 31, hi = lane >> 5;
     const int qg = wid >> 1, s = wid & 1;
     const int koff = (KW == 2 * DQK) ? s * DQK : 0, voff = (VW == 2 * DV) ? s * DV : 0;
@@ -382,13 +386,19 @@
     const int qrow = qg * 32 + r32, qrow_c = qrow < u.nq ? qrow : u.nq - 1;
     const bf16_t* qp = u.Q + (size_t)qrow_c * u.ldq + ((MODE == 2) ? 0 : s * 64) + hi * 8;
     bf16x8 qf[4];
-    if (MODE != 2) {
+    if (MODE != 2 && !F32) {
 #pragma unroll
         for (int d0 = 0; d0 < 4; ++d0) qf[d0] = *(const bf16x8*)(qp + d0 * 16);
     }
     const int pq = u.qpos0 + qrow;
     const int cq = (u.qpos0 + qg * 32) >> 6;
-    float slope2 = 0.f; if (MODE == 1) slope2 = __builtin_amdgcn_exp2f(-2.0f * (float)(u.head + 1)) * LOG2E;
+    float slope2 = 0.f;
+    bf16x8 kaugA = {0, 0, 0, 0, 0, 0, 0, 0}, kaugB = {0, 0, 0, 0, 0, 0, 0, 0}, qaug = {0, 0, 0, 0, 0, 0, 0, 0};
+    if (MODE == 1) {
+        slope2 = __builtin_amdgcn_exp2f(-2.0f * (float)(u.head + 1)) * LOG2E;
+        if (!F32 && hi == 0) { kaugA[0] = (short)(__float_as_uint((float)r32) >> 16); kaugB[0] = (short)(__float_as_uint((float)(32 + r32)) >> 16);
+            qaug[0] = (short)(__float_as_uint(__builtin_amdgcn_exp2f((float)(1 - 2 * u.head))) >> 16); }
+    }
     const float* rb = relb + (size_t)(u.head + s) * 257;
     float m_run = -1e30f, l_run = 0.f;
     f32x16 o[NDB];
@@ -400,19 +410,26 @@
 #define ATT_LOAD(t) do { const int t_ = (t); const bool s0_ = t_ < u.nt0; const void* kb_ = s0_ ? u.K0 : u.K1; const void* vb_ = s0_ ? u.V0 : u.V1; const int ld_ = s0_ ? u.ld0 : u.ld1; \
         const int rb_ = s0_ ? 64 * t_ : 64 * (t_ - u.nt0); const int lim_ = s0_ ? 0x7fffffff : u.n1 - 1; \
         _Pragma("unroll") for (int i_ = 0; i_ < NKP; ++i_) { const int p_ = tid + 512 * i_; int row_ = rb_ + p_ / (KW / 8); row_ = row_ < lim_ ? row_ : lim_; piece_load(kr[i_], kb_, (size_t)row_ * ld_ + (p_ % (KW / 8)) * 8); } \
-        _Pragma("unroll") for (int i_ = 0; i_ < NVP; ++i_) { const int w_ = (tid >> 6) + 8 * i_; int row_ = rb_ + 16 * (w_ & 3) + (lane & 15); row_ = row_ < lim_ ? row_ : lim_; piece_load(vr[i_], vb_, (size_t)row_ * ld_ + (4 * (w_ >> 2) + (lane >> 4)) * 8); } } while (0)
-    if (u.tb < u.te) ATT_LOAD(u.tb);
-    for (int t = u.tb; t < u.te; ++t) {
-        __syncthreads();
-#pragma unroll
-        for (int i = 0; i < NKP; ++i) { const int p = tid + 512 * i; *(LAS u32x4*)(lds + (p / (KW / 8)) * KSTRB + (p % (KW / 8)) * 16) = piece_bf16(kr[i]); }
-#pragma unroll
-        for (int i = 0; i < NVP; ++i) { const int w = (tid >> 6) + 8 * i; const int row = 16 * (w & 3) + (lane & 15), c8 = 4 * (w >> 2) + (lane >> 4); const u32x4 b = piece_bf16(vr[i]);
-            LAS bf16_t* vp = (LAS bf16_t*)(lds + VOFFB + (c8 * 8) * VSTRB) + row;
-            vp[0 * (VSTRB / 2)] = (bf16_t)(b.x & 0xffffu); vp[1 * (VSTRB / 2)] = (bf16_t)(b.x >> 16); vp[2 * (VSTRB / 2)] = (bf16_t)(b.y & 0xffffu); vp[3 * (VSTRB / 2)] = (bf16_t)(b.y >> 16);
-            vp[4 * (VSTRB / 2)] = (bf16_t)(b.z & 0xffffu); vp[5 * (VSTRB / 2)] = (bf16_t)(b.z >> 16); vp[6 * (VSTRB / 2)] = (bf16_t)(b.w & 0xffffu); vp[7 * (VSTRB / 2)] = (bf16_t)(b.w >> 16); }
-        __syncthreads();
-        if (t + 1 < u.te) ATT_LOAD(t + 1);
+        if (VT) { _Pragma("unroll") for (int i_ = 0; i_ < NVP; ++i_) { const int p_ = tid + 512 * i_; piece_load(vr[i_], u.V1, (size_t)(p_ >> 3) * u.ldv1 + 64 * t_ + (p_ & 7) * 8); } } \
+        else { _Pragma("unroll") for (int i_ = 0; i_ < NVP; ++i_) { const int w_ = (tid >> 6) + 8 * i_; int row_ = rb_ + 16 * (w_ & 3) + (lane & 15); row_ = row_ < lim_ ? row_ : lim_; piece_load(vr[i_], vb_, (size_t)row_ * ld_ + (4 * (w_ >> 2) + (lane >> 4)) * 8); } } } while (0)
+#define ATT_WRITE(buf) do { LAS unsigned char* b_ = (buf); \
+        _Pragma("unroll") for (int i_ = 0; i_ < NKP; ++i_) { const int p_ = tid + 512 * i_; *(LAS u32x4*)(b_ + (p_ / (KW / 8)) * KSTRB + (p_ % (KW / 8)) * 16) = piece_bf16(kr[i_]); } \
+        if (VT) { _Pragma("unroll") for (int i_ = 0; i_ < NVP; ++i_) { const int p_ = tid + 512 * i_; const u32x4 w4_ = piece_bf16(vr[i_]); LAS unsigned char* vp_ = b_ + VOFFB + (p_ >> 3) * VSTRB + (p_ & 7) * 16; \
+                *(LAS u32x2*)vp_ = (u32x2){w4_.x, w4_.y}; *(LAS u32x2*)(vp_ + 8) = (u32x2){w4_.z, w4_.w}; } } \
+        else { _Pragma("unroll") for (int i_ = 0; i_ < NVP; ++i_) { const int w_ = (tid >> 6) + 8 * i_; const int row_ = 16 * (w_ & 3) + (lane & 15), c8_ = 4 * (w_ >> 2) + (lane >> 4); const u32x4 b4_ = piece_bf16(vr[i_]); \
+                LAS bf16_t* vp_ = (LAS bf16_t*)(b_ + VOFFB + (c8_ * 8) * VSTRB) + row_; \
+                vp_[0 * (VSTRB / 2)] = (bf16_t)(b4_.x & 0xffffu); vp_[1 * (VSTRB / 2)] = (bf16_t)(b4_.x >> 16); vp_[2 * (VSTRB / 2)] = (bf16_t)(b4_.y & 0xffffu); vp_[3 * (VSTRB / 2)] = (bf16_t)(b4_.y >> 16); \
+                vp_[4 * (VSTRB / 2)] = (bf16_t)(b4_.z & 0xffffu); vp_[5 * (VSTRB / 2)] = (bf16_t)(b4_.z >> 16); vp_[6 * (VSTRB / 2)] = (bf16_t)(b4_.w & 0xffffu); vp_[7 * (VSTRB / 2)] = (bf16_t)(b4_.w >> 16); } } } while (0)
+    const int nt = u.te - u.tb;
+    ATT_LOAD(u.te - 1);
+    ATT_WRITE(lds);
+    if (nt > 1) ATT_LOAD(u.te - 2);
+    __syncthreads();
+    for (int j = 0; j < nt; ++j) {
+        const int t = u.te - 1 - j;
+        LAS unsigned char* cur = lds + (j & 1) * STAGE;
+        if (j + 1 < nt) ATT_WRITE(lds + ((j + 1) & 1) * STAGE);
+        if (!F32 && j + 2 < nt) ATT_LOAD(t - 2);
         const int ck = (u.kpos0 + 64 * t) >> 6;
         bool vis = active;
         if (MODE == 0) vis = vis && (ck <= cq) && (ck >= cq - 8);
@@ -421,64 +438,76 @@
             f32x16 sA, sB;
 #pragma unroll
             for (int r = 0; r < 16; ++r) { sA[r] = 0.f; sB[r] = 0.f; }
+            const bool aug = (MODE == 1) && !F32 && (ck < cq);
+            if (MODE == 1 && !F32 && aug) {
+                sA = __builtin_amdgcn_mfma_f32_32x32x16_bf16(kaugA, qaug, sA, 0, 0, 0);
+                sB = __builtin_amdgcn_mfma_f32_32x32x16_bf16(kaugB, qaug, sB, 0, 0, 0);
+            }
             if (MODE != 2) {
 #pragma unroll
                 for (int d0 = 0; d0 < 4; ++d0) {
-                    const bf16x8 ka = *(const LAS bf16x8*)(lds + r32 * KSTRB + (koff + d0 * 16 + hi * 8) * 2);
-                    const bf16x8 kb = *(const LAS bf16x8*)(lds + (32 + r32) * KSTRB + (koff + d0 * 16 + hi * 8) * 2);
-                    sA = __builtin_amdgcn_mfma_f32_32x32x16_bf16(ka, qf[d0], sA, 0, 0, 0);
-                    sB = __builtin_amdgcn_mfma_f32_32x32x16_bf16(kb, qf[d0], sB, 0, 0, 0);
+                    const bf16x8 ka = *(const LAS bf16x8*)(cur + r32 * KSTRB + (koff + d0 * 16 + hi * 8) * 2);
+                    const bf16x8 kb = *(const LAS bf16x8*)(cur + (32 + r32) * KSTRB + (koff + d0 * 16 + hi * 8) * 2);
+                    const bf16x8 q = F32 ? *(const bf16x8*)(qp + d0 * 16) : qf[d0];
+                    sA = __builtin_amdgcn_mfma_f32_32x32x16_bf16(ka, q, sA, 0, 0, 0);
+                    sB = __builtin_amdgcn_mfma_f32_32x32x16_bf16(kb, q, sB, 0, 0, 0);
                 }
             } else {
 #pragma unroll 4
                 for (int d0 = 0; d0 < 16; ++d0) {
                     const bf16x8 q = *(const bf16x8*)(qp + d0 * 16);
-                    const bf16x8 ka = *(const LAS bf16x8*)(lds + r32 * KSTRB + (koff + d0 * 16 + hi * 8) * 2);
-                    const bf16x8 kb = *(const LAS bf16x8*)(lds + (32 + r32) * KSTRB + (koff + d0 * 16 + hi * 8) * 2);
+                    const bf16x8 ka = *(const LAS bf16x8*)(cur + r32 * KSTRB + (koff + d0 * 16 + hi * 8) * 2);
+                    const bf16x8 kb = *(const LAS bf16x8*)(cur + (32 + r32) * KSTRB + (koff + d0 * 16 + hi * 8) * 2);
                     sA = __builtin_amdgcn_mfma_f32_32x32x16_bf16(ka, q, sA, 0, 0, 0);
                     sB = __builtin_amdgcn_mfma_f32_32x32x16_bf16(kb, q, sB, 0, 0, 0);
                 }
             }
+            float SC = SCL, off = 0.f;
             const int rel0 = pq - (u.kpos0 + 64 * t) - 4 * hi;
-            if (MODE == 1) { const float bf = (float)rel0;
-#pragma unroll
-                for (int r = 0; r < 16; ++r) { const float c = (float)((r & 3) + 8 * (r >> 2));
-                    sA[r] = sA[r] * SCL - slope2 * __builtin_fabsf(bf - c); sB[r] = sB[r] * SCL - slope2 * __builtin_fabsf(bf - c - 32.0f); }
+            if (MODE == 1) {
+                if (aug) off = slope2 * (float)(pq - (u.kpos0 + 64 * t));
+                else { const float bf = (float)rel0; SC = 1.0f;
+#pragma unroll
+                    for (int r = 0; r < 16; ++r) { const float c = (float)((r & 3) + 8 * (r >> 2));
+                        sA[r] = sA[r] * SCL - slope2 * __builtin_fabsf(bf - c); sB[r] = sB[r] * SCL - slope2 * __builtin_fabsf(bf - c - 32.0f); }
+                }
             } else if (MODE == 0) {
                 const int wmin = (u.qpos0 + qg * 32) - (u.kpos0 + 64 * t + 63);
-                if (wmin >= 128) { const float cb = rb[256] * LOG2E;
-#pragma unroll
-                    for (int r = 0; r < 16; ++r) { sA[r] = sA[r] * SCL + cb; sB[r] = sB[r] * SCL + cb; }
-                } else {
+                if (wmin >= 128) off = -rb[256] * LOG2E;
+                else { SC = 1.0f;
 #pragma unroll
                     for (int r = 0; r < 16; ++r) { const int c = (r & 3) + 8 * (r >> 2);
                         int ra = rel0 - c, rbb = rel0 - c - 32; ra = ra < -128 ? -128 : (ra > 128 ? 128 : ra); rbb = rbb < -128 ? -128 : (rbb > 128 ? 128 : rbb);
                         sA[r] = sA[r] * SCL + rb[ra + 128] * LOG2E; sB[r] = sB[r] * SCL + rb[rbb + 128] * LOG2E; }
                 }
-            } else {
-#pragma unroll
-                for (int r = 0; r < 16; ++r) { sA[r] *= SCL; sB[r] *= SCL; }
             }
             if (64 * (t + 1) > u.nkeys) {
                 const int k0 = 64 * t + 4 * hi;
 #pragma unroll
                 for (int r = 0; r < 16; ++r) { const int c = (r & 3) + 8 * (r >> 2); if (k0 + c >= u.nkeys) sA[r] = -INFINITY; if (k0 + c + 32 >= u.nkeys) sB[r] = -INFINITY; }
             }
-            float mx = fmaxf(sA[0], sB[0]);
-#pragma unroll
-            for (int r = 1; r < 16; ++r) mx = fmaxf(mx, fmaxf(sA[r], sB[r]));
-            mx = fmaxf(mx, __shfl_xor(mx, 32));
-            const float m_new = fmaxf(m_run, mx);
-            const float alpha = __builtin_amdgcn_exp2f(m_run - m_new);
-            m_run = m_new;
-            float rs = 0.f;
-#pragma unroll
-            for (int r = 0; r < 16; ++r) { sA[r] = __builtin_amdgcn_exp2f(sA[r] - m_new); sB[r] = __builtin_amdgcn_exp2f(sB[r] - m_new); rs += sA[r] + sB[r]; }
-            l_run = l_run * alpha + rs;
-#pragma unroll
-            for (int db = 0; db < NDB; ++db)
-#pragma unroll
-                for (int r = 0; r < 16; ++r) o[db][r] *= alpha;
+            float mxa = __builtin_fmaxf(__builtin_fmaxf(sA[0], sA[1]), sB[0]), mxb = __builtin_fmaxf(__builtin_fmaxf(sA[2], sA[3]), sB[1]);
+            mxa = __builtin_fmaxf(__builtin_fmaxf(mxa, sB[2]), sB[3]);
+#pragma unroll
+            for (int r = 4; r < 16; r += 4) { mxa = __builtin_fmaxf(__builtin_fmaxf(mxa, sA[r]), sA[r + 1]); mxb = __builtin_fmaxf(__builtin_fmaxf(mxb, sA[r + 2]), sA[r + 3]);
+                mxa = __builtin_fmaxf(__builtin_fmaxf(mxa, sB[r]), sB[r + 1]); mxb = __builtin_fmaxf(__builtin_fmaxf(mxb, sB[r + 2]), sB[r + 3]); }
+            float mx = __builtin_fmaxf(mxa, mxb);
+            mx = __builtin_fmaxf(mx, __shfl_xor(mx, 32));
+            const float smax = mx * SC - off;
+            if (__any(smax > m_run + THR)) {
+                const float m_new = __builtin_fmaxf(m_run, smax);
+                const float alpha = __builtin_amdgcn_exp2f(m_run - m_new);
+                m_run = m_new; l_run *= alpha;
+#pragma unroll
+                for (int db = 0; db < NDB; ++db)
+#pragma unroll
+                    for (int r = 0; r < 16; ++r) o[db][r] *= alpha;
+            }
+            const float cs = -(off + m_run);
+            float rs0 = 0.f, rs1 = 0.f;
+#pragma unroll
+            for (int r = 0; r < 16; ++r) { sA[r] = __builtin_amdgcn_exp2f(__builtin_fmaf(sA[r], SC, cs)); sB[r] = __builtin_amdgcn_exp2f(__builtin_fmaf(sB[r], SC, cs)); rs0 += sA[r]; rs1 += sB[r]; }
+            l_run += rs0 + rs1;
             u32x4 pa0, pa1, pb0, pb1;
             pa0.x = cvt_pk_bf16(sA[0], sA[1]); pa0.y = cvt_pk_bf16(sA[2], sA[3]); pa0.z = cvt_pk_bf16(sA[4], sA[5]); pa0.w = cvt_pk_bf16(sA[6], sA[7]);
             pa1.x = cvt_pk_bf16(sA[8], sA[9]); pa1.y = cvt_pk_bf16(sA[10], sA[11]); pa1.z = cvt_pk_bf16(sA[12], sA[13]); pa1.w = cvt_pk_bf16(sA[14], sA[15]);
@@ -486,17 +515,21 @@
             pb1.x = cvt_pk_bf16(sB[8], sB[9]); pb1.y = cvt_pk_bf16(sB[10], sB[11]); pb1.z = cvt_pk_bf16(sB[12], sB[13]); pb1.w = cvt_pk_bf16(sB[14], sB[15]);
 #pragma unroll
             for (int db = 0; db < NDB; ++db) {
-                const LAS unsigned char* vrow = lds + VOFFB + (voff + db * 32 + r32) * VSTRB + hi * 8;
+                const LAS unsigned char* vrow = cur + VOFFB + (voff + db * 32 + r32) * VSTRB + hi * 8;
 #define ATT_VF(base) ({ const s16x4 lo_ = *(const LAS s16x4*)(vrow + (base) * 2), hi_ = *(const LAS s16x4*)(vrow + ((base) + 8) * 2); (bf16x8){lo_[0], lo_[1], lo_[2], lo_[3], hi_[0], hi_[1], hi_[2], hi_[3]}; })
                 o[db] = __builtin_amdgcn_mfma_f32_32x32x16_bf16(ATT_VF(0), __builtin_bit_cast(bf16x8, pa0), o[db], 0, 0, 0);
                 o[db] = __builtin_amdgcn_mfma_f32_32x32x16_bf16(ATT_VF(16), __builtin_bit_cast(bf16x8, pa1), o[db], 0, 0, 0);
                 o[db] = __builtin_amdgcn_mfma_f32_32x32x16_bf16(ATT_VF(32), __builtin_bit_cast(bf16x8, pb0), o[db], 0, 0, 0);
                 o[db] = __builtin_amdgcn_mfma_f32_32x32x16_bf16(ATT_VF(48), __builtin_bit_cast(bf16x8, pb1), o[db], 0, 0, 0);
 #undef ATT_VF
-            }
-        }
+                if (F32) __builtin_amdgcn_sched_barrier(0);
+            }
+        }
+        if (F32 && j + 2 < nt) ATT_LOAD(t - 2);
+        __syncthreads();
     }
 #undef ATT_LOAD
+#undef ATT_WRITE
     const float l_tot = l_run + __shfl_xor(l_run, 32);
     const float linv = 1.0f / l_tot;
     if (MODE != 1) {
@@ -509,7 +542,6 @@
                     *(u32x2*)(op + db * 32 + 8 * g) = w; }
         }
     } else {
-        __syncthreads();
         LAS float* X = (LAS float*)lds + (size_t)qg * 64 * 64 + lane;
         if (s == 1 && active) {
 #pragma unroll
@@ -548,20 +580,46 @@
     const int gw = bx * 8 + wave, NGW = G * 8;
     unsigned char* ws = args.ws; float* out = args.out;
     unsigned* ctl = (unsigned*)(ws + WS_CTL);
-    const float* x_p = args.in[0]; const float* x_s = args.in[1];
-    const float* cak = args.in[2]; const float* cav = args.in[3]; const float* cbk = args.in[4]; const float* cbv = args.in[5];
-    const float* cmk = args.in[6]; const float* cmv = args.in[7]; const float* memp = args.in[8];
-    const float* b_gate = args.in[11]; const float* rel_bias = args.in[12]; const float* lam_qk = args.in[13]; const float* subln = args.in[14];
-    const float* ng = args.in[21];
-    bf16_t* W_UP1 = (bf16_t*)(ws + WS_UP1); bf16_t* W_DN1 = (bf16_t*)(ws + WS_DN1); bf16_t* W_ING = (bf16_t*)(ws + WS_ING); bf16_t* W_BRA = (bf16_t*)(ws + WS_BRA);
-    bf16_t* W_BRB = (bf16_t*)(ws + WS_BRB); bf16_t* W_OUT = (bf16_t*)(ws + WS_OUT); bf16_t* W_MQ = (bf16_t*)(ws + WS_MQ); bf16_t* W_MKV = (bf16_t*)(ws + WS_MKV);
-    bf16_t* W_MO = (bf16_t*)(ws + WS_MO); bf16_t* W_UP2 = (bf16_t*)(ws + WS_UP2); bf16_t* W_DN2 = (bf16_t*)(ws + WS_DN2);
-    bf16_t* MKB = (bf16_t*)(ws + WS_MKB); bf16_t* MEMN = (bf16_t*)(ws + WS_MEMN); bf16_t* XN = (bf16_t*)(ws + WS_XN); bf16_t* ACT = (bf16_t*)(ws + WS_ACT);
-    float* DF = (float*)(ws + WS_DF); float* H = (float*)(ws + WS_H); bf16_t* QKV = (bf16_t*)(ws + WS_QKV); bf16_t* GATES = (bf16_t*)(ws + WS_GATES);
-    bf16_t* YA = (bf16_t*)(ws + WS_YA); bf16_t* YB = (bf16_t*)(ws + WS_YB); bf16_t* MKS = (bf16_t*)(ws + WS_MKS);
-    bf16_t* QM = QKV;
-    bf16_t* OM = ACT;
-
+#define x_p (args.in[0])
+#define x_s (args.in[1])
+#define cak (args.in[2])
+#define cav (args.in[3])
+#define cbk (args.in[4])
+#define cbv (args.in[5])
+#define cmk (args.in[6])
+#define cmv (args.in[7])
+#define memp (args.in[8])
+#define b_gate (args.in[11])
+#define rel_bias (args.in[12])
+#define lam_qk (args.in[13])
+#define subln (args.in[14])
+#define ng (args.in[21])
+#define W_UP1 ((bf16_t*)(ws + WS_UP1))
+#define W_DN1 ((bf16_t*)(ws + WS_DN1))
+#define W_ING ((bf16_t*)(ws + WS_ING))
+#define W_BRA ((bf16_t*)(ws + WS_BRA))
+#define W_BRB ((bf16_t*)(ws + WS_BRB))
+#define W_OUT ((bf16_t*)(ws + WS_OUT))
+#define W_MQ ((bf16_t*)(ws + WS_MQ))
+#define W_MKV ((bf16_t*)(ws + WS_MKV))
+#define W_MO ((bf16_t*)(ws + WS_MO))
+#define W_UP2 ((bf16_t*)(ws + WS_UP2))
+#define W_DN2 ((bf16_t*)(ws + WS_DN2))
+#define MKB ((bf16_t*)(ws + WS_MKB))
+#define MEMN ((bf16_t*)(ws + WS_MEMN))
+#define XN ((bf16_t*)(ws + WS_XN))
+#define ACT ((bf16_t*)(ws + WS_ACT))
+#define DF ((float*)(ws + WS_DF))
+#define H ((float*)(ws + WS_H))
+#define QKV ((bf16_t*)(ws + WS_QKV))
+#define GATES ((bf16_t*)(ws + WS_GATES))
+#define YA ((bf16_t*)(ws + WS_YA))
+#define YB ((bf16_t*)(ws + WS_YB))
+#define MKS ((bf16_t*)(ws + WS_MKS))
+#define QM QKV
+#define OM ACT
+#define VTA ACT
+#define VTB (ACT + (size_t)NB * 512 * SEQ)
     const int lo = args.ph_lo, hi_ph = args.ph_hi;
 #ifndef PH_MASK
 #define PH_MASK 0xffffffffu
@@ -621,49 +679,63 @@
         for (int m = gw; m < MT; m += NGW) res_row<false>(m < MP ? x_p + (size_t)m * DM : x_s + (size_t)(m - MP) * DM, DF + (size_t)m * DM, ng + 1 * DM, 0.5f, H + (size_t)m * DM, ng + 2 * DM, XN + (size_t)m * DM, lane);
     }
     SEAM(3);
-    if (IN(4)) { EpiInGate e{QKV, GATES, b_gate, out}; GEMM_PHASE(EpiInGate, e, XN, W_ING, MT, NING, DM, bx); }
+    if (IN(4)) { EpiInGate e{QKV, GATES, b_gate, out, VTA, VTB}; GEMM_PHASE(EpiInGate, e, XN, W_ING, MT, NING, DM, bx); }
     SEAM(4);
     if (IN(5)) {
         float lam;
         { const float a = lam_qk[lane] * lam_qk[64 + lane], b = lam_qk[128 + lane] * lam_qk[192 + lane]; lam = expf(wave_sum(a)) - expf(wave_sum(b)) + 0.2f; }
-        constexpr int N_SD = DB * 4, N_PD = NB * 4 * 128, N_PB = NB * 4 * 128, N_SB = DB * 4, N_ALL = N_SD + N_PD + N_PB + N_SB;
+        constexpr int N_SD = DB * 4, N_SB = DB * 4, N_PD = NB * 4 * 128, N_PB = NB * 4 * 128;
         volatile LAS unsigned* qw = (volatile LAS unsigned*)(lds + LDS_QW);
+#ifndef REP5
+#define REP5 1
+#endif
+        for (int rep = 0; rep < REP5; ++rep) {
         for (;;) {
             __syncthreads();
-            if (tid == 0) qw[0] = atomicAdd(&ctl[0], 1u);
+            if (tid == 0) qw[0] = atomicAdd(&ctl[4 + 2 * rep], 1u);
             __syncthreads();
-            int idx = (int)qw[0];
-            if (idx >= N_ALL) break;
+            const int idx = __builtin_amdgcn_readfirstlane((int)qw[0]);
+            if (idx >= N_SD + N_SB) break;
             AUnit u;
             if (idx < N_SD) {
                 const int n = idx >> 2, h = idx & 3; const size_t row0 = MP + (size_t)n * DS;
                 u.Q = QKV + row0 * NIN + 1536 + h * 128; u.ldq = NIN; u.nq = DS; u.qpos0 = PAST;
                 u.K0 = cbk + (size_t)n * PAST * 512 + h * 128; u.V0 = cbv + (size_t)n * PAST * 512 + h * 128; u.ld0 = 512; u.nt0 = PAST / 64;
-                u.K1 = out + O_BKS + (size_t)n * DS * 512 + h * 128; u.V1 = out + O_BVS + (size_t)n * DS * 512 + h * 128; u.ld1 = 512; u.n1 = DS;
+                u.K1 = out + O_BKS + (size_t)n * DS * 512 + h * 128; u.V1 = out + O_BVS + (size_t)n * DS * 512 + h * 128; u.ld1 = 512; u.ldv1 = 0; u.n1 = DS;
                 u.kpos0 = 0; u.tb = 0; u.te = PAST / 64 + 1; u.nkeys = PAST + DS; u.head = h; u.O = YB + row0 * 512 + h * 128; u.ldo = 512;
                 attn_unit<1, true>(lds, u, lam, rel_bias, subln);
-            } else if (idx < N_SD + N_PD) {
-                const int j = idx - N_SD, qb = 127 - (j >> 3), n = (j >> 2) & 1, h = j & 3; const size_t row0 = (size_t)n * SEQ + 128 * qb;
+            } else {
+                const int j = idx - N_SD, n = j >> 2, hp = j & 3; const size_t row0 = MP + (size_t)n * DS;
+                u.Q = QKV + row0 * NIN + hp * 128; u.ldq = NIN; u.nq = DS; u.qpos0 = PAST;
+                u.K0 = cak + (size_t)n * LA * 512 + hp * 128; u.V0 = cav + (size_t)n * LA * 512 + hp * 128; u.ld0 = 512; u.nt0 = LA / 64;
+                u.K1 = out + O_AKS + ((size_t)n * LA + (LA - DS)) * 512 + hp * 128; u.V1 = out + O_AVS + ((size_t)n * LA + (LA - DS)) * 512 + hp * 128; u.ld1 = 512; u.ldv1 = 0; u.n1 = DS;
+                u.kpos0 = PAST - LA; u.tb = 1; u.te = LA / 64 + 1; u.nkeys = LA + DS; u.head = 2 * hp; u.O = YA + row0 * 512 + hp * 128; u.ldo = 512;
+                attn_unit<0, true>(lds, u, lam, rel_bias, subln);
+            }
+        }
+        for (;;) {
+            __syncthreads();
+            if (tid == 0) qw[0] = atomicAdd(&ctl[5 + 2 * rep], 1u);
+            __syncthreads();
+            const int idx = __builtin_amdgcn_readfirstlane((int)qw[0]);
+            if (idx >= N_PD + N_PB) break;
+            AUnit u;
+            if (idx < N_PD) {
+                const int j = idx, qb = 127 - (j >> 3), n = (j >> 2) & 1, h = j & 3; const size_t row0 = (size_t)n * SEQ + 128 * qb;
                 u.Q = QKV + row0 * NIN + 1536 + h * 128; u.ldq = NIN; u.nq = 128; u.qpos0 = 128 * qb;
                 u.K0 = nullptr; u.V0 = nullptr; u.ld0 = 0; u.nt0 = 0;
-                u.K1 = QKV + (size_t)n * SEQ * NIN + 2048 + h * 128; u.V1 = QKV + (size_t)n * SEQ * NIN + 2560 + h * 128; u.ld1 = NIN; u.n1 = 0x7fffffff;
+                u.K1 = QKV + (size_t)n * SEQ * NIN + 2048 + h * 128; u.V1 = VTB + ((size_t)n * 512 + h * 128) * SEQ; u.ld1 = NIN; u.ldv1 = SEQ; u.n1 = 0x7fffffff;
                 u.kpos0 = 0; u.tb = 0; u.te = 2 * qb + 2; u.nkeys = 0x7fffffff; u.head = h; u.O = YB + row0 * 512 + h * 128; u.ldo = 512;
                 attn_unit<1, false>(lds, u, lam, rel_bias, subln);
-            } else if (idx < N_SD + N_PD + N_PB) {
-                const int j = idx - N_SD - N_PD, qb = 127 - (j >> 3), n = (j >> 2) & 1, hp = j & 3; const size_t row0 = (size_t)n * SEQ + 128 * qb;
+            } else {
+                const int j = idx - N_PD, qb = 127 - (j >> 3), n = (j >> 2) & 1, hp = j & 3; const size_t row0 = (size_t)n * SEQ + 128 * qb;
                 u.Q = QKV + row0 * NIN + hp * 128; u.ldq = NIN; u.nq = 128; u.qpos0 = 128 * qb;
                 u.K0 = nullptr; u.V0 = nullptr; u.ld0 = 0; u.nt0 = 0;
-                u.K1 = QKV + (size_t)n * SEQ * NIN + 512 + hp * 128; u.V1 = QKV + (size_t)n * SEQ * NIN + 1024 + hp * 128; u.ld1 = NIN; u.n1 = 0x7fffffff;
+                u.K1 = QKV + (size_t)n * SEQ * NIN + 512 + hp * 128; u.V1 = VTA + ((size_t)n * 512 + hp * 128) * SEQ; u.ld1 = NIN; u.ldv1 = SEQ; u.n1 = 0x7fffffff;
                 u.kpos0 = 0; u.tb = (2 * qb - 8 > 0) ? 2 * qb - 8 : 0; u.te = 2 * qb + 2; u.nkeys = 0x7fffffff; u.head = 2 * hp; u.O = YA + row0 * 512 + hp * 128; u.ldo = 512;
                 attn_unit<0, false>(lds, u, lam, rel_bias, subln);
-            } else {
-                const int j = idx - N_SD - N_PD - N_PB, n = j >> 2, hp = j & 3; const size_t row0 = MP + (size_t)n * DS;
-                u.Q = QKV + row0 * NIN + hp * 128; u.ldq = NIN; u.nq = DS; u.qpos0 = PAST;
-                u.K0 = cak + (size_t)n * LA * 512 + hp * 128; u.V0 = cav + (size_t)n * LA * 512 + hp * 128; u.ld0 = 512; u.nt0 = LA / 64;
-                u.K1 = out + O_AKS + ((size_t)n * LA + (LA - DS)) * 512 + hp * 128; u.V1 = out + O_AVS + ((size_t)n * LA + (LA - DS)) * 512 + hp * 128; u.ld1 = 512; u.n1 = DS;
-                u.kpos0 = PAST - LA; u.tb = 1; u.te = LA / 64 + 1; u.nkeys = LA + DS; u.head = 2 * hp; u.O = YA + row0 * 512 + hp * 128; u.ldo = 512;
-                attn_unit<0, true>(lds, u, lam, rel_bias, subln);
-            }
+            }
+        }
         }
     }
     SEAM(5);
@@ -684,9 +756,9 @@
             __syncthreads();
             if (tid == 0) qw[0] = atomicAdd(&ctl[1], 1u);
             __syncthreads();
-            int idx = (int)qw[0];
+            const int idx = __builtin_amdgcn_readfirstlane((int)qw[0]);
             if (idx >= N_ALL) break;
-            AUnit u; u.qpos0 = 0; u.kpos0 = 0; u.tb = 0; u.te = MEMT / 64; u.nkeys = 0x7fffffff; u.ldq = DM; u.ldo = DM;
+            AUnit u; u.ldv1 = 0; u.qpos0 = 0; u.kpos0 = 0; u.tb = 0; u.te = MEMT / 64; u.nkeys = 0x7fffffff; u.ldq = DM; u.ldo = DM;
             if (idx < N_S) {
                 const int n = idx >> 2, h = idx & 3; const size_t row0 = MP + (size_t)n * DS;
                 u.Q = QM + row0 * DM + h * 256; u.nq = DS; u.head = h;
```

New measurement: 4.314 ms. 13.1% less time.
